# Kernel tuning notes

Measured on AMD Instinct MI355X. Metric: run time of the kernel, lower is better.

## Reference

```python
"""One inference step (prompt group + sample group) of a hybrid decoder layer stack.

Each layer: adaLN-modulated residual stream -> ONE combined input projection whose columns are
partitioned between a sliding-window GQA head group (8 q heads / 2 kv heads, head_dim 64,
window 128, learned per-head attention sinks, partial rotary theta=5e5 on the first 16 dims
of each head) and a retention head group (4 heads, dk=dv=128, multi-scale exponential decay,
chunkwise recurrent form, per-head group norm, swish gate) -> concat over head groups ->
ONE output projection -> gated DeepNorm post-LayerNorm residual; then an adaLN-modulated
SwiGLU FFN with the same residual rule: x <- LN(alpha*x + (1+gate)*sublayer(x*(1+scale)+shift)).

Inputs:
  x_prompt (BATCH, SEQ, D_MODEL), x_sample (DEC_BATCH, DEC_SEQ, D_MODEL)
  c_prompt (BATCH, D_MODEL), c_sample (DEC_BATCH, D_MODEL)
  cache_k, cache_v (DEPTH, DEC_BATCH, WINDOW, ATT_KV_HEADS, HEAD_DIM): rotated keys / values of
      positions PAST_LEN-WINDOW .. PAST_LEN-1
  state_ret (DEPTH, DEC_BATCH, RET_HEADS, RET_DK, RET_DV): retention state after PAST_LEN tokens
Outputs (tuple):
  y_prompt (BATCH, SEQ, D_MODEL), y_sample (DEC_BATCH, DEC_SEQ, D_MODEL),
  new_k_prompt, new_v_prompt (DEPTH, BATCH, WINDOW, ATT_KV_HEADS, HEAD_DIM),
  new_ret_prompt (DEPTH, BATCH, RET_HEADS, RET_DK, RET_DV),
  new_k_sample, new_v_sample (DEPTH, DEC_BATCH, WINDOW, ATT_KV_HEADS, HEAD_DIM),
  new_ret_sample (DEPTH, DEC_BATCH, RET_HEADS, RET_DK, RET_DV)
"""
import math
import jax, jax.numpy as jnp
from jax import lax
import numpy as np

D_MODEL = 1024
BATCH = 8
SEQ = 4096
DEPTH = 1
DEC_BATCH = 128
DEC_SEQ = 1
PAST_LEN = 16384

ATT_HEADS = 8
ATT_KV_HEADS = 2
ATT_GROUP = ATT_HEADS // ATT_KV_HEADS
HEAD_DIM = 64
WINDOW = 128
ATT_BLOCK = WINDOW
ROPE_DIMS = HEAD_DIM // 4
ROPE_THETA = 500000.0
RET_HEADS = 4
RET_DK = 128
RET_DV = 128
RET_CHUNK = 128
RET_THETA = 10000.0
ATT_WIDTH = ATT_HEADS * HEAD_DIM
KV_WIDTH = ATT_KV_HEADS * HEAD_DIM
RET_QK_WIDTH = RET_HEADS * RET_DK
RET_WIDTH = RET_HEADS * RET_DV
MIX_WIDTH = ATT_WIDTH + RET_WIDTH
IN_SPLITS = (ATT_WIDTH, KV_WIDTH, KV_WIDTH, RET_QK_WIDTH, RET_QK_WIDTH, RET_WIDTH, RET_WIDTH)
IN_WIDTH = sum(IN_SPLITS)
D_FF = -(-8 * D_MODEL // (3 * 256)) * 256
DEEPNORM_ALPHA = (2 * DEPTH) ** 0.25
DEEPNORM_BETA = (8 * DEPTH) ** -0.25
LN_EPS = 1e-5
GN_EPS = 1e-6


def layer_norm(x, w, b):
    xf = x.astype(jnp.float32)
    mu = jnp.mean(xf, -1, keepdims=True)
    var = jnp.mean(jnp.square(xf - mu), -1, keepdims=True)
    return ((xf - mu) * lax.rsqrt(var + LN_EPS) * w.astype(jnp.float32) + b.astype(jnp.float32)).astype(x.dtype)


def rope(x, pos, n_rot, theta):
    half = n_rot // 2
    inv = theta ** (-jnp.arange(half, dtype=jnp.float32) / half)
    ang = pos.astype(jnp.float32)[:, None] * inv[None, :]
    cos = jnp.cos(ang)[:, None, :]
    sin = jnp.sin(ang)[:, None, :]
    xf = x.astype(jnp.float32)
    x1 = xf[..., :half]
    x2 = xf[..., half:n_rot]
    out = jnp.concatenate([x1 * cos - x2 * sin, x2 * cos + x1 * sin, xf[..., n_rot:]], -1)
    return out.astype(x.dtype)


def ada_mod(c, w_ada, b_ada):
    m = jax.nn.silu(c) @ w_ada + b_ada
    shift, scale, gate = jnp.split(m, 3, axis=-1)
    return shift[:, None, :], scale[:, None, :], gate[:, None, :]


def project_in(h, w_in):
    z = h @ w_in
    return jnp.split(z, np.cumsum(IN_SPLITS)[:-1].tolist(), axis=-1)


def attend(q, k, v, qpos, kpos, sinks):
    s = jnp.einsum('bnqhgd,bnkhd->bnhgqk', q, k).astype(jnp.float32) * (HEAD_DIM ** -0.5)
    dist = qpos[:, :, None] - kpos[:, None, :]
    mask = (dist >= 0) & (dist <= WINDOW) & (kpos[:, None, :] >= 0)
    s = jnp.where(mask[None, :, None, None], s, -jnp.inf)
    sink = sinks.astype(jnp.float32).reshape(ATT_KV_HEADS, ATT_GROUP)[None, None, :, :, None, None]
    m = jnp.maximum(jnp.max(s, -1, keepdims=True), sink)
    p = jnp.exp(s - m)
    w = p / (jnp.sum(p, -1, keepdims=True) + jnp.exp(sink - m))
    o = jnp.einsum('bnhgqk,bnkhd->bnqhgd', w.astype(v.dtype), v)
    B, N, Lq = o.shape[:3]
    return o.reshape(B, N * Lq, ATT_WIDTH)


def retention_log_decay():
    return jnp.log1p(-jnp.exp(jnp.linspace(math.log(1.0 / 32), math.log(1.0 / 512), RET_HEADS))).astype(jnp.float32)


def retention_chunk(S, q, k, v, log_gamma):
    q = q.astype(jnp.float32)
    k = k.astype(jnp.float32)
    v = v.astype(jnp.float32)
    Sf = S.astype(jnp.float32)
    L = q.shape[1]
    idx = jnp.arange(L, dtype=jnp.float32)
    diff = idx[:, None] - idx[None, :]
    decay = jnp.where(diff[None] >= 0, jnp.exp(log_gamma[:, None, None] * jnp.maximum(diff, 0.0)[None]), 0.0)
    scores = jnp.einsum('bihd,bjhd->bhij', q, k) * decay[None]
    o = jnp.einsum('bhij,bjhe->bihe', scores, v)
    q_dec = q * jnp.exp(log_gamma[None, :] * (idx[:, None] + 1.0))[None, :, :, None]
    o = o + jnp.einsum('bihd,bhde->bihe', q_dec, Sf)
    k_dec = k * jnp.exp(log_gamma[None, :] * (L - 1.0 - idx[:, None]))[None, :, :, None]
    S_new = jnp.exp(log_gamma * L)[None, :, None, None] * Sf + jnp.einsum('bjhd,bjhe->bhde', k_dec, v)
    return S_new.astype(S.dtype), o


def retention_output(o, g, gn_w):
    mu = jnp.mean(o, -1, keepdims=True)
    var = jnp.mean(jnp.square(o - mu), -1, keepdims=True)
    n = ((o - mu) * lax.rsqrt(var + GN_EPS)).reshape(o.shape[0], o.shape[1], RET_WIDTH)
    n = n * gn_w.astype(jnp.float32)
    return (jax.nn.silu(g.astype(jnp.float32)) * n).astype(g.dtype)


def split_heads(q, k, v, rq, rk, rv, pos):
    B, L, _ = q.shape
    q = rope(q.reshape(B, L, ATT_HEADS, HEAD_DIM), pos, ROPE_DIMS, ROPE_THETA)
    k = rope(k.reshape(B, L, ATT_KV_HEADS, HEAD_DIM), pos, ROPE_DIMS, ROPE_THETA)
    v = v.reshape(B, L, ATT_KV_HEADS, HEAD_DIM)
    rq = rope(rq.reshape(B, L, RET_HEADS, RET_DK), pos, RET_DK, RET_THETA)
    rk = rope(rk.reshape(B, L, RET_HEADS, RET_DK), pos, RET_DK, RET_THETA) * (RET_DK ** -0.5)
    rv = rv.reshape(B, L, RET_HEADS, RET_DV)
    return q, k, v, rq, rk, rv


def mixer_prompt(h, w_in, sinks, gn_w, w_out):
    B, S, _ = h.shape
    q, k, v, rq, rk, rv, rg = project_in(h, w_in)
    pos = jnp.arange(S, dtype=jnp.int32)
    q, k, v, rq, rk, rv = split_heads(q, k, v, rq, rk, rv, pos)
    nb = S // ATT_BLOCK
    qb = q.reshape(B, nb, ATT_BLOCK, ATT_KV_HEADS, ATT_GROUP, HEAD_DIM)
    kb = k.reshape(B, nb, ATT_BLOCK, ATT_KV_HEADS, HEAD_DIM)
    vb = v.reshape(B, nb, ATT_BLOCK, ATT_KV_HEADS, HEAD_DIM)
    pad = ((0, 0), (1, 0), (0, 0), (0, 0), (0, 0))
    k_band = jnp.concatenate([jnp.pad(kb, pad)[:, :-1], kb], axis=2)
    v_band = jnp.concatenate([jnp.pad(vb, pad)[:, :-1], vb], axis=2)
    qpos = pos.reshape(nb, ATT_BLOCK)
    kpos = (jnp.arange(nb, dtype=jnp.int32)[:, None] - 1) * ATT_BLOCK + jnp.arange(2 * ATT_BLOCK, dtype=jnp.int32)[None, :]
    att = attend(qb, k_band, v_band, qpos, kpos, sinks)
    nc = S // RET_CHUNK
    to_chunks = lambda t: jnp.moveaxis(t.reshape(B, nc, RET_CHUNK, RET_HEADS, t.shape[-1]), 1, 0)
    log_gamma = retention_log_decay()
    S0 = jnp.zeros((B, RET_HEADS, RET_DK, RET_DV), jnp.float32)
    S_fin, o = lax.scan(lambda st, xs: retention_chunk(st, xs[0], xs[1], xs[2], log_gamma), S0,
                        (to_chunks(rq), to_chunks(rk), to_chunks(rv)))
    o = jnp.moveaxis(o, 0, 1).reshape(B, S, RET_HEADS, RET_DV)
    ret = retention_output(o, rg, gn_w)
    y = jnp.concatenate([att, ret], -1) @ w_out
    return y, k[:, S - WINDOW:], v[:, S - WINDOW:], S_fin


def mixer_sample(h, cache_k, cache_v, state, w_in, sinks, gn_w, w_out):
    B, L, _ = h.shape
    q, k, v, rq, rk, rv, rg = project_in(h, w_in)
    pos = PAST_LEN + jnp.arange(L, dtype=jnp.int32)
    q, k, v, rq, rk, rv = split_heads(q, k, v, rq, rk, rv, pos)
    k_all = jnp.concatenate([cache_k.astype(k.dtype), k], axis=1)
    v_all = jnp.concatenate([cache_v.astype(v.dtype), v], axis=1)
    kpos = PAST_LEN - WINDOW + jnp.arange(WINDOW + L, dtype=jnp.int32)
    att = attend(q.reshape(B, 1, L, ATT_KV_HEADS, ATT_GROUP, HEAD_DIM), k_all[:, None], v_all[:, None],
                 pos[None], kpos[None], sinks)
    S_new, o = retention_chunk(state, rq, rk, rv, retention_log_decay())
    ret = retention_output(o, rg, gn_w)
    y = jnp.concatenate([att, ret], -1) @ w_out
    return y, k_all[:, L:], v_all[:, L:], S_new


def swiglu(h, w_up, w_down):
    g, u = jnp.split(h @ w_up, 2, axis=-1)
    return (jax.nn.silu(g) * u) @ w_down


def setup_inputs(seed: int = 0) -> dict:
    key = jax.random.key(seed)
    ks = jax.random.split(key, 24)
    nrm = lambda k, shape, s: jax.random.normal(k, shape, jnp.float32) * s
    D = D_MODEL
    return {
        'x_prompt': nrm(ks[0], (BATCH, SEQ, D), 1.0),
        'x_sample': nrm(ks[1], (DEC_BATCH, DEC_SEQ, D), 1.0),
        'c_prompt': nrm(ks[2], (BATCH, D), 1.0),
        'c_sample': nrm(ks[3], (DEC_BATCH, D), 1.0),
        'cache_k': nrm(ks[4], (DEPTH, DEC_BATCH, WINDOW, ATT_KV_HEADS, HEAD_DIM), 1.0),
        'cache_v': nrm(ks[5], (DEPTH, DEC_BATCH, WINDOW, ATT_KV_HEADS, HEAD_DIM), 1.0),
        'state_ret': nrm(ks[6], (DEPTH, DEC_BATCH, RET_HEADS, RET_DK, RET_DV), 0.5),
        'w_ada_mix': nrm(ks[7], (DEPTH, D, 3 * D), 0.1 * D ** -0.5),
        'b_ada_mix': nrm(ks[8], (DEPTH, 3 * D), 0.01),
        'w_in': nrm(ks[9], (DEPTH, D, IN_WIDTH), D ** -0.5),
        'att_sinks': nrm(ks[10], (DEPTH, ATT_HEADS), 1.0),
        'ret_gn_w': 1.0 + nrm(ks[11], (DEPTH, RET_WIDTH), 0.01),
        'w_out': nrm(ks[12], (DEPTH, MIX_WIDTH, D), DEEPNORM_BETA * MIX_WIDTH ** -0.5),
        'ln1_w': 1.0 + nrm(ks[13], (DEPTH, D), 0.01),
        'ln1_b': nrm(ks[14], (DEPTH, D), 0.01),
        'w_ada_ffn': nrm(ks[15], (DEPTH, D, 3 * D), 0.1 * D ** -0.5),
        'b_ada_ffn': nrm(ks[16], (DEPTH, 3 * D), 0.01),
        'w_up': nrm(ks[17], (DEPTH, D, 2 * D_FF), D ** -0.5),
        'w_down': nrm(ks[18], (DEPTH, D_FF, D), DEEPNORM_BETA * D_FF ** -0.5),
        'ln2_w': 1.0 + nrm(ks[19], (DEPTH, D), 0.01),
        'ln2_b': nrm(ks[20], (DEPTH, D), 0.01),
    }


def reference(x_prompt, x_sample, c_prompt, c_sample, cache_k, cache_v, state_ret,
              w_ada_mix, b_ada_mix, w_in, att_sinks, ret_gn_w, w_out, ln1_w, ln1_b,
              w_ada_ffn, b_ada_ffn, w_up, w_down, ln2_w, ln2_b):
    yp, ys = x_prompt, x_sample
    kp_l, vp_l, sp_l, ks_l, vs_l, ss_l = [], [], [], [], [], []
    for l in range(DEPTH):
        shp, scp, gtp = ada_mod(c_prompt, w_ada_mix[l], b_ada_mix[l])
        shs, scs, gts = ada_mod(c_sample, w_ada_mix[l], b_ada_mix[l])
        mp, kp, vp, sp = mixer_prompt(yp * (1.0 + scp) + shp, w_in[l], att_sinks[l], ret_gn_w[l], w_out[l])
        ms, ks, vs, ss = mixer_sample(ys * (1.0 + scs) + shs, cache_k[l], cache_v[l], state_ret[l],
                                      w_in[l], att_sinks[l], ret_gn_w[l], w_out[l])
        yp = layer_norm(DEEPNORM_ALPHA * yp + (1.0 + gtp) * mp, ln1_w[l], ln1_b[l])
        ys = layer_norm(DEEPNORM_ALPHA * ys + (1.0 + gts) * ms, ln1_w[l], ln1_b[l])
        shp, scp, gtp = ada_mod(c_prompt, w_ada_ffn[l], b_ada_ffn[l])
        shs, scs, gts = ada_mod(c_sample, w_ada_ffn[l], b_ada_ffn[l])
        fp = swiglu(yp * (1.0 + scp) + shp, w_up[l], w_down[l])
        fs = swiglu(ys * (1.0 + scs) + shs, w_up[l], w_down[l])
        yp = layer_norm(DEEPNORM_ALPHA * yp + (1.0 + gtp) * fp, ln2_w[l], ln2_b[l])
        ys = layer_norm(DEEPNORM_ALPHA * ys + (1.0 + gts) * fs, ln2_w[l], ln2_b[l])
        kp_l.append(kp); vp_l.append(vp); sp_l.append(sp)
        ks_l.append(ks); vs_l.append(vs); ss_l.append(ss)
    new_k_prompt = jnp.stack(kp_l, 0)
    new_v_prompt = jnp.stack(vp_l, 0)
    new_ret_prompt = jnp.stack(sp_l, 0)
    new_k_sample = jnp.stack(ks_l, 0)
    new_v_sample = jnp.stack(vs_l, 0)
    new_ret_sample = jnp.stack(ss_l, 0)
    return (yp, ys, new_k_prompt, new_v_prompt, new_ret_prompt, new_k_sample, new_v_sample, new_ret_sample)
```

## Files before the change

### kernel.hip

```cpp
#include <hip/hip_runtime.h>
#include <hip/hip_cooperative_groups.h>
#include <cstdio>
namespace cg = cooperative_groups;

#define LAS __attribute__((address_space(3)))
typedef unsigned short bf16_t;
typedef short bf16x8 __attribute__((ext_vector_type(8)));
typedef float f32x4 __attribute__((ext_vector_type(4)));
typedef unsigned u32x4 __attribute__((ext_vector_type(4)));
typedef unsigned u32x2 __attribute__((ext_vector_type(2)));

constexpr int DM = 1024, SEQ = 4096, NBATCH = 8, TP = NBATCH * SEQ  , NS = 128, TV = TP + NS  , TPAD = TP + 256  ;
constexpr int INW = 2816, DFF = 2816, PAST = 16384;
constexpr float ALPHA = 1.189207115002721f;
constexpr float RK_SCALE = 0.08838834764831845f;
constexpr size_t O_YP = 0, O_YS = (size_t)TP * DM, O_KP = O_YS + (size_t)NS * DM, O_VP = O_KP + 131072, O_RP = O_VP + 131072,
                 O_KS = O_RP + 524288, O_VS = O_KS + 2097152, O_RS = O_VS + 2097152;
constexpr size_t al256(size_t x) { return (x + 255) & ~(size_t)255; }
constexpr size_t WS_WIN = 0;
constexpr size_t WS_WOUT = WS_WIN + (size_t)INW * DM * 2;
constexpr size_t WS_WUP = WS_WOUT + (size_t)DM * DM * 2;
constexpr size_t WS_WDOWN = WS_WUP + (size_t)2 * DFF * DM * 2;
constexpr size_t WS_WADA = WS_WDOWN + (size_t)DM * DFF * 2;
constexpr size_t WS_SC = WS_WADA + (size_t)6144 * DM * 2;
constexpr size_t WS_MOD = WS_SC + (size_t)256 * DM * 2;
constexpr size_t WS_ROPEA = WS_MOD + (size_t)256 * 6144 * 4;
constexpr size_t WS_ROPER = al256(WS_ROPEA + (size_t)4097 * 16 * 4);
constexpr size_t WS_STAT1 = al256(WS_ROPER + (size_t)4097 * 128 * 4);
constexpr size_t WS_STAT2 = WS_STAT1 + (size_t)TPAD * 2 * 4;
constexpr size_t WS_H = al256(WS_STAT2 + (size_t)TPAD * 2 * 4);
constexpr size_t WS_Z = WS_H + (size_t)TPAD * DM * 2;
constexpr size_t WS_MIX = WS_Z + (size_t)TPAD * INW * 2;
constexpr size_t WS_SST = WS_MIX + (size_t)TPAD * DM * 2;
constexpr size_t WS_BAR = WS_SST + (size_t)1024 * 16384 * 2;
constexpr size_t WS_END = WS_BAR + 16384;

struct Params {
    const float *x_prompt, *x_sample, *c_prompt, *c_sample, *cache_k, *cache_v, *state_ret, *w_ada_mix, *b_ada_mix, *w_in, *att_sinks, *ret_gn_w, *w_out,
        *ln1_w, *ln1_b, *w_ada_ffn, *b_ada_ffn, *w_up, *w_down, *ln2_w, *ln2_b;
    float* out; unsigned char* ws;
};

__device__ __forceinline__ unsigned cvt_pk_bf16(float lo, float hi) { unsigned r; asm volatile("v_cvt_pk_bf16_f32 %0, %1, %2" : "=v"(r) : "v"(lo), "v"(hi)); return r; }
__device__ __forceinline__ float bf2f(bf16_t b) { return __uint_as_float(((unsigned)b) << 16); }
__device__ __forceinline__ bf16_t f2bf(float f) { return (bf16_t)(cvt_pk_bf16(f, 0.f) & 0xffffu); }
__device__ __forceinline__ float bflo(unsigned u) { return __uint_as_float(u << 16); }
__device__ __forceinline__ float bfhi(unsigned u) { return __uint_as_float(u & 0xffff0000u); }
__device__ __forceinline__ float silu_f(float v) { return v / (1.f + __expf(-v)); }
__device__ __forceinline__ float log_gamma(int h) {
    return h == 0 ? -0.0317486983145803f : (h == 1 ? -0.012479111952334388f : (h == 2 ? -0.004933717393740471f : -0.0019550348358033506f));
}
__device__ __forceinline__ int att_dim(int p) { if (p >= 16) return p; const int g = p >> 3, j = p & 7; return j < 4 ? 4 * g + j : 8 + 4 * g + (j - 4); }
__device__ __forceinline__ int ret_dim(int p) { const int g = p >> 3, j = p & 7; return j < 4 ? 4 * g + j : 64 + 4 * g + (j - 4); }
__device__ __forceinline__ int in_col(int P) {
    if (P < 640) return (P & ~63) + att_dim(P & 63);
    if (P >= 768 && P < 1792) { const int p = (P - 768) & 127; return P - p + ret_dim(p); }
    return P;
}
__device__ __forceinline__ int up_col(int P) { const int pn = P >> 8, q = P & 255; return q < 128 ? pn * 128 + q : DFF + pn * 128 + (q - 128); }

namespace pg8 {
constexpr int BM = 256, BK = 64, HALF = 128, HTB = HALF * BK * 2, STAGE_BYTES = 8 * HTB, NXCD = 8, WGM = 8;
__device__ __forceinline__ int lds_byte(int r, int c) { const int st = (r >> 4) * 2 + (c >> 5), rr = r & 15, cc = c & 31, ob = rr * 64 + cc * 2; return st * 1024 + (ob ^ (((ob >> 9) & 1) << 5)); }
__device__ __forceinline__ void stage_rc(int b, int& R, int& C) { const int st = b / 1024, sb = b % 1024, swz = sb ^ (((sb >> 9) & 1) << 5); R = (st >> 1) * 16 + swz / 64; C = (st & 1) * 32 + (swz % 64) / 2; }
__device__ __forceinline__ int perm32(int rho) { const int n = rho >> 4, i = rho & 15; return 8 * (i >> 2) + 4 * n + (i & 3); }
struct Unit { int pm, pn; };
struct Gemm { const bf16_t* A; const bf16_t* Bt; int M, N, K; };
struct StaticOrder {
    int nM, nN, nwg, G, c;
    __device__ void init(int M, int N, int G_, int c_) { nM = M / BM; nN = N / BM; nwg = nM * nN; G = G_; c = c_; }
    __device__ bool next(int i, Unit& u) const {
        const long L = (long)i * G + c; if (L >= nwg) return false;
        int wgid = (int)L; { const int q = nwg / NXCD, r = nwg % NXCD, xcd = wgid % NXCD, off = wgid / NXCD; wgid = (xcd < r ? xcd * (q + 1) : r * (q + 1) + (xcd - r) * q) + off; }
        const int nig = WGM * nN, gid = wgid / nig, fm = gid * WGM, gsz = (nM - fm) < WGM ? (nM - fm) : WGM;
        u.pm = fm + ((wgid % nig) % gsz); u.pn = (wgid % nig) / gsz; return true;
    }
};

template <class Epi, class Sched>
__device__ __forceinline__ void gemm_phase(LAS unsigned char* lds, const Gemm g, const Sched& S, const Epi& E) {
    const int tid = threadIdx.x, wid = __builtin_amdgcn_readfirstlane(tid >> 6), lane = tid & 63, wr = wid >> 2, wc = wid & 3, fr = lane & 15, fq = lane >> 4;
    const int K = g.K, nt = K / BK;
    unsigned voffA[2], voffB[2];
#pragma unroll
    for (int i = 0; i < 2; ++i) { int R, C; stage_rc(tid * 16 + i * 8192, R, C); const int Rb = Epi::PERM ? ((R & ~31) + perm32(R & 31)) : R;
        voffA[i] = (unsigned)(R * K + C) * 2u; voffB[i] = (unsigned)(Rb * K + C) * 2u; }
    const size_t kstep = (size_t)(BK * 2);
    const size_t hstep = (size_t)HALF * K * 2;
    const size_t tstep = 2 * hstep;
    const unsigned ldsw = (unsigned)wid * 1024u;
    const int aoff = lds_byte(wr * 64 + fr, fq * 8), boff = lds_byte(wc * 32 + fr, fq * 8);
#define PG8_SA(b, h) (((b) * 2 + (h)) * HTB)
#define PG8_SB(b, h) ((4 + (b) * 2 + (h)) * HTB)
#define PG8_STAGE(bufoff, gbase, voff) do { _Pragma("unroll") for (int _i = 0; _i < 2; ++_i) \
        __builtin_amdgcn_global_load_lds((const unsigned*)((const char*)(gbase) + (voff)[_i]), (LAS unsigned*)(lds + (bufoff) + ldsw + _i * 8192), 16, 0, 0); } while (0)
#define PG8_LDA(dst, b, h) do { _Pragma("unroll") for (int m = 0; m < 4; ++m) _Pragma("unroll") for (int k = 0; k < 2; ++k) dst[m][k] = *(const LAS bf16x8*)(lds + PG8_SA(b, h) + aoff + m * 2048 + k * 1024); } while (0)
#define PG8_LDB(dst, b, h) do { _Pragma("unroll") for (int n = 0; n < 2; ++n) _Pragma("unroll") for (int k = 0; k < 2; ++k) dst[n][k] = *(const LAS bf16x8*)(lds + PG8_SB(b, h) + boff + n * 2048 + k * 1024); } while (0)
#define PG8_MMA(ai, bj, At, Bt) do { __builtin_amdgcn_s_setprio(1); _Pragma("unroll") for (int m = 0; m < 4; ++m) _Pragma("unroll") for (int n = 0; n < 2; ++n) _Pragma("unroll") for (int k = 0; k < 2; ++k) \
        acc[ai][bj][m][n] = __builtin_amdgcn_mfma_f32_16x16x32_bf16(Bt[n][k], At[m][k], acc[ai][bj][m][n], 0, 0, 0); __builtin_amdgcn_s_setprio(0); } while (0)
#define PG8_WAIT_V(n) asm volatile("s_waitcnt vmcnt(" #n ")" ::: "memory")
#define PG8_WAIT_L(n) asm volatile("s_waitcnt lgkmcnt(" #n ")" ::: "memory")
#define PG8_BAR __builtin_amdgcn_s_barrier()
#define PG8_SCHED __builtin_amdgcn_sched_barrier(0)
    Unit cur, nxt; int ui = 0;
    if (!S.next(0, cur)) return;
    f32x4 acc[2][2][4][2];
#pragma unroll
    for (int a = 0; a < 2; ++a)
#pragma unroll
        for (int b = 0; b < 2; ++b)
#pragma unroll
            for (int m = 0; m < 4; ++m)
#pragma unroll
                for (int n = 0; n < 2; ++n) acc[a][b][m][n] = (f32x4){0.f, 0.f, 0.f, 0.f};
    bf16x8 At[4][2], B0[2][2], B1[2][2];
    const char* cA = (const char*)g.A + (size_t)cur.pm * tstep; const char* cB = (const char*)g.Bt + (size_t)cur.pn * tstep;
    PG8_STAGE(PG8_SB(0, 0), cB, voffB); PG8_STAGE(PG8_SA(0, 0), cA, voffA); PG8_STAGE(PG8_SB(0, 1), cB + hstep, voffB); PG8_STAGE(PG8_SA(0, 1), cA + hstep, voffA);
    if (wr == 1) PG8_BAR;
    PG8_WAIT_V(4); PG8_BAR;
    PG8_STAGE(PG8_SB(1, 0), cB + kstep, voffB); PG8_STAGE(PG8_SA(1, 0), cA + kstep, voffA); PG8_STAGE(PG8_SB(1, 1), cB + hstep + kstep, voffB);
    PG8_WAIT_V(6); PG8_BAR;
    for (;;) {
        const bool has_next = S.next(ui + 1, nxt);
        const char* nA = has_next ? (const char*)g.A + (size_t)nxt.pm * tstep : cA; const char* nB = has_next ? (const char*)g.Bt + (size_t)nxt.pn * tstep : cB;
        for (int t = 0; t < nt; t += 2) {
            const bool last = (t == nt - 2);
            const char* a1 = cA + (size_t)(t + 1) * kstep;
            const char* a2 = last ? nA : cA + (size_t)(t + 2) * kstep; const char* b2 = last ? nB : cB + (size_t)(t + 2) * kstep;
            const char* a3 = a2 + kstep; const char* b3 = b2 + kstep;
            PG8_LDB(B0, 0, 0); PG8_SCHED; PG8_LDA(At, 0, 0); PG8_STAGE(PG8_SA(1, 1), a1 + hstep, voffA);
            PG8_WAIT_L(8); PG8_BAR; PG8_WAIT_L(0); PG8_MMA(0, 0, At, B0); PG8_BAR; PG8_SCHED;
            PG8_LDB(B1, 0, 1); PG8_STAGE(PG8_SB(0, 0), b2, voffB);
            PG8_BAR; PG8_WAIT_L(0); PG8_MMA(0, 1, At, B1); PG8_BAR;
            PG8_LDA(At, 0, 1); PG8_STAGE(PG8_SA(0, 0), a2, voffA);
            PG8_BAR; PG8_WAIT_L(0); PG8_MMA(1, 0, At, B0); PG8_BAR; PG8_SCHED;
            PG8_STAGE(PG8_SB(0, 1), b2 + hstep, voffB);
            PG8_WAIT_V(6); PG8_BAR; PG8_MMA(1, 1, At, B1); PG8_BAR;
            PG8_LDB(B0, 1, 0); PG8_SCHED; PG8_LDA(At, 1, 0); PG8_STAGE(PG8_SA(0, 1), a2 + hstep, voffA);
            PG8_WAIT_L(8); PG8_BAR; PG8_WAIT_L(0); PG8_MMA(0, 0, At, B0); PG8_BAR; PG8_SCHED;
            PG8_LDB(B1, 1, 1); PG8_STAGE(PG8_SB(1, 0), b3, voffB);
            PG8_BAR; PG8_WAIT_L(0); PG8_MMA(0, 1, At, B1); PG8_BAR;
            PG8_LDA(At, 1, 1); PG8_STAGE(PG8_SA(1, 0), a3, voffA);
            PG8_BAR; PG8_WAIT_L(0); PG8_MMA(1, 0, At, B0); PG8_BAR; PG8_SCHED;
            PG8_STAGE(PG8_SB(1, 1), b3 + hstep, voffB);
            PG8_WAIT_V(6); PG8_BAR; PG8_MMA(1, 1, At, B1); PG8_BAR;
        }
        E(acc, cur, wr, wc, fr, fq);
        if (!has_next) break;
#pragma unroll
        for (int a = 0; a < 2; ++a)
#pragma unroll
            for (int b = 0; b < 2; ++b)
#pragma unroll
                for (int m = 0; m < 4; ++m)
#pragma unroll
                    for (int n = 0; n < 2; ++n) acc[a][b][m][n] = (f32x4){0.f, 0.f, 0.f, 0.f};
        cur = nxt; cA = nA; cB = nB; ++ui;
    }
    PG8_WAIT_V(0);
    if (wr == 0) PG8_BAR;
    PG8_BAR;
#undef PG8_SA
#undef PG8_SB
#undef PG8_STAGE
#undef PG8_LDA
#undef PG8_LDB
#undef PG8_MMA
#undef PG8_WAIT_V
#undef PG8_WAIT_L
#undef PG8_BAR
#undef PG8_SCHED
}
}
using pg8::Unit;

struct EpiAda {
    static constexpr bool PERM = false;
    float* mod; const float* b_mix; const float* b_ffn;
    __device__ __forceinline__ void operator()(const f32x4 (&acc)[2][2][4][2], const Unit& u, int wr, int wc, int fr, int fq) const {
#pragma unroll
        for (int ai = 0; ai < 2; ++ai)
#pragma unroll
            for (int m = 0; m < 4; ++m) {
                const int r = u.pm * 256 + ai * 128 + wr * 64 + m * 16 + fr;
#pragma unroll
                for (int bj = 0; bj < 2; ++bj)
#pragma unroll
                    for (int n = 0; n < 2; ++n) {
                        const int c = u.pn * 256 + bj * 128 + wc * 32 + n * 16 + fq * 4;
                        const f32x4 bv = c < 3072 ? *(const f32x4*)(b_mix + c) : *(const f32x4*)(b_ffn + c - 3072);
                        *(f32x4*)(mod + (size_t)r * 6144 + c) = acc[ai][bj][m][n] + bv;
                    }
            }
    }
};

struct EpiIn {
    static constexpr bool PERM = true;
    bf16_t* Z; const float* ropeA; const float* ropeR; float* out;
    __device__ __forceinline__ void operator()(const f32x4 (&acc)[2][2][4][2], const Unit& u, int wr, int wc, int fr, int fq) const {
#pragma unroll
        for (int bj = 0; bj < 2; ++bj) {
            const int cb128 = u.pn * 256 + bj * 128;
            const int cb = cb128 + wc * 32 + fq * 8;
            const int region = cb128 < 512 ? 0 : (cb128 < 640 ? 1 : (cb128 < 768 ? 2 : (cb128 < 1280 ? 3 : (cb128 < 1792 ? 4 : 5))));
#pragma unroll
            for (int ai = 0; ai < 2; ++ai)
#pragma unroll
                for (int m = 0; m < 4; ++m) {
                    const int r0 = u.pm * 256 + ai * 128 + wr * 64 + m * 16;
                    if (r0 >= TV) continue;
                    const int r = r0 + fr;
                    const int pos = r < TP ? (r & 4095) : 4096;
                    f32x4 v0 = acc[ai][bj][m][0], v1 = acc[ai][bj][m][1];
                    if (region <= 1) {
                        const int p = cb & 63;
                        if (p < 16) {
                            const int grp = p >> 3;
                            const f32x4 cs = *(const f32x4*)(ropeA + pos * 16 + 4 * grp), sn = *(const f32x4*)(ropeA + pos * 16 + 8 + 4 * grp);
                            const f32x4 a = v0 * cs - v1 * sn, b = v1 * cs + v0 * sn; v0 = a; v1 = b;
                        }
                    } else if (region == 3 || region == 4) {
                        const int g = (cb & 127) >> 3;
                        const f32x4 cs = *(const f32x4*)(ropeR + pos * 128 + 4 * g), sn = *(const f32x4*)(ropeR + pos * 128 + 64 + 4 * g);
                        f32x4 a = v0 * cs - v1 * sn, b = v1 * cs + v0 * sn;
                        if (region == 4) { a *= RK_SCALE; b *= RK_SCALE; }
                        v0 = a; v1 = b;
                    }
                    u32x4 pk; pk[0] = cvt_pk_bf16(v0[0], v0[1]); pk[1] = cvt_pk_bf16(v0[2], v0[3]); pk[2] = cvt_pk_bf16(v1[0], v1[1]); pk[3] = cvt_pk_bf16(v1[2], v1[3]);
                    *(u32x4*)(Z + (size_t)r * INW + cb) = pk;
                    if (region == 1 || region == 2) {
                        const int kvh = (cb >> 6) & 1, p = cb & 63;
                        int d0 = p, d1 = p + 4;
                        if (region == 1 && p < 16) { const int grp = p >> 3; d0 = 4 * grp; d1 = 8 + 4 * grp; }
                        float* dst = nullptr;
                        if (r < TP) { if (pos >= SEQ - 128) dst = out + (region == 1 ? O_KP : O_VP) + ((size_t)((r >> 12) * 128 + (pos - (SEQ - 128))) * 2 + kvh) * 64; }
                        else dst = out + (region == 1 ? O_KS : O_VS) + ((size_t)((r - TP) * 128 + 127) * 2 + kvh) * 64;
                        if (dst) { *(f32x4*)(dst + d0) = v0; *(f32x4*)(dst + d1) = v1; }
                    }
                }
        }
    }
};

struct EpiRes {
    static constexpr bool PERM = false;
    const float* baseP; const float* baseS; float* R; const float* mod; int gate_off; float* stat;
    __device__ __forceinline__ void operator()(const f32x4 (&acc)[2][2][4][2], const Unit& u, int wr, int wc, int fr, int fq) const {
#pragma unroll
        for (int ai = 0; ai < 2; ++ai)
#pragma unroll
            for (int m = 0; m < 4; ++m) {
                const int r0 = u.pm * 256 + ai * 128 + wr * 64 + m * 16;
                if (r0 >= TV) continue;
                const int r = r0 + fr;
                const int mrow = r < TP ? 128 + (r >> 12) : r - TP;
                const float* gate = mod + (size_t)mrow * 6144 + gate_off;
                const float* base = r < TP ? baseP + (size_t)r * DM : baseS + (size_t)(r - TP) * DM;
                float s = 0.f, ss = 0.f;
#pragma unroll
                for (int bj = 0; bj < 2; ++bj)
#pragma unroll
                    for (int n = 0; n < 2; ++n) {
                        const int c = u.pn * 256 + bj * 128 + wc * 32 + n * 16 + fq * 4;
                        const f32x4 xv = *(const f32x4*)(base + c), gv = *(const f32x4*)(gate + c);
                        const f32x4 res = ALPHA * xv + (1.f + gv) * acc[ai][bj][m][n];
                        *(f32x4*)(R + (size_t)r * DM + c) = res;
                        s += res[0] + res[1] + res[2] + res[3];
                        ss += res[0] * res[0] + res[1] * res[1] + res[2] * res[2] + res[3] * res[3];
                    }
                s += __shfl_xor(s, 16); ss += __shfl_xor(ss, 16);
                s += __shfl_xor(s, 32); ss += __shfl_xor(ss, 32);
                if (fq == 0) { atomicAdd(stat + 2 * r, s); atomicAdd(stat + 2 * r + 1, ss); }
            }
    }
};

struct EpiUp {
    static constexpr bool PERM = true;
    bf16_t* F;
    __device__ __forceinline__ void operator()(const f32x4 (&acc)[2][2][4][2], const Unit& u, int wr, int wc, int fr, int fq) const {
#pragma unroll
        for (int ai = 0; ai < 2; ++ai)
#pragma unroll
            for (int m = 0; m < 4; ++m) {
                const int r0 = u.pm * 256 + ai * 128 + wr * 64 + m * 16;
                if (r0 >= TV) continue;
                const int r = r0 + fr;
                float f[8];
#pragma unroll
                for (int n = 0; n < 2; ++n)
#pragma unroll
                    for (int i = 0; i < 4; ++i) { const float g = acc[ai][0][m][n][i]; f[n * 4 + i] = silu_f(g) * acc[ai][1][m][n][i]; }
                u32x4 pk; pk[0] = cvt_pk_bf16(f[0], f[1]); pk[1] = cvt_pk_bf16(f[2], f[3]); pk[2] = cvt_pk_bf16(f[4], f[5]); pk[3] = cvt_pk_bf16(f[6], f[7]);
                *(u32x4*)(F + (size_t)r * DFF + u.pn * 128 + wc * 32 + fq * 8) = pk;
            }
    }
};

__device__ void phase_prep(const Params& p, unsigned char* shm) {
    const int tid = threadIdx.x;
    bf16_t* tile = (bf16_t*)shm;
    for (int tt = blockIdx.x; tt < 1152; tt += gridDim.x) {
        const float* src; bf16_t* dst; int ld, K, mode, t;
        if (tt < 176) { t = tt; src = p.w_in; ld = INW; K = DM; dst = (bf16_t*)(p.ws + WS_WIN); mode = 1; }
        else if (tt < 240) { t = tt - 176; src = p.w_out; ld = DM; K = DM; dst = (bf16_t*)(p.ws + WS_WOUT); mode = 0; }
        else if (tt < 592) { t = tt - 240; src = p.w_up; ld = 2 * DFF; K = DM; dst = (bf16_t*)(p.ws + WS_WUP); mode = 2; }
        else if (tt < 768) { t = tt - 592; src = p.w_down; ld = DM; K = DFF; dst = (bf16_t*)(p.ws + WS_WDOWN); mode = 0; }
        else if (tt < 960) { t = tt - 768; src = p.w_ada_mix; ld = 3072; K = DM; dst = (bf16_t*)(p.ws + WS_WADA); mode = 0; }
        else { t = tt - 960; src = p.w_ada_ffn; ld = 3072; K = DM; dst = (bf16_t*)(p.ws + WS_WADA) + (size_t)3072 * DM; mode = 0; }
        const int nkt = K / 256, rt = t / nkt, kt = t % nkt;
        const int P = rt * 64 + (tid & 63);
        const int L = mode == 1 ? in_col(P) : (mode == 2 ? up_col(P) : P);
        const float* sp = src + (size_t)(kt * 256 + (tid >> 6)) * ld + L;
#pragma unroll
        for (int i = 0; i < 32; ++i) tile[(tid & 63) * 264 + (tid >> 6) + 8 * i] = f2bf(sp[(size_t)(8 * i) * ld]);
        __syncthreads();
        { const int pr = tid >> 3, kc = tid & 7;
#pragma unroll
          for (int j = 0; j < 4; ++j) *(u32x4*)(dst + (size_t)(rt * 64 + pr) * K + kt * 256 + (kc + 8 * j) * 8) = *(const u32x4*)(tile + pr * 264 + (kc + 8 * j) * 8); }
        __syncthreads();
    }
    const int gt = blockIdx.x * 512 + tid, gs = gridDim.x * 512;
    bf16_t* sc = (bf16_t*)(p.ws + WS_SC);
    for (int i = gt; i < 256 * DM; i += gs) { const int r = i >> 10, k = i & 1023; float v = 0.f; if (r < 128) v = silu_f(p.c_sample[r * DM + k]); else if (r < 136) v = silu_f(p.c_prompt[(r - 128) * DM + k]); sc[i] = f2bf(v); }
    float* st = (float*)(p.ws + WS_STAT1);
    for (int i = gt; i < TPAD * 4; i += gs) st[i] = 0.f;
    float* ra = (float*)(p.ws + WS_ROPEA); float* rr = (float*)(p.ws + WS_ROPER);
    for (int i = gt; i < 4097 * 72; i += gs) {
        const int pos = i / 72, f = i % 72;
        const double pv = pos < 4096 ? (double)pos : (double)PAST;
        const double inv = f < 8 ? exp(-13.122363377404328 * (double)f / 8.0) : exp(-9.210340371976184 * (double)(f - 8) / 64.0);
        const double ang = pv * inv;
        const double kk = rint(ang * 0.15915494309189535);
        const float red = (float)(ang - kk * 6.283185307179586);
        const float cs = cosf(red), sn = sinf(red);
        if (f < 8) { ra[pos * 16 + f] = cs; ra[pos * 16 + 8 + f] = sn; } else { rr[pos * 128 + (f - 8)] = cs; rr[pos * 128 + 64 + (f - 8)] = sn; }
    }
}

__device__ void phase_modulate(const Params& p) {
    const float* mod = (const float*)(p.ws + WS_MOD); bf16_t* H = (bf16_t*)(p.ws + WS_H);
    const int gt = blockIdx.x * 512 + threadIdx.x, gs = gridDim.x * 512;
    for (int i = gt; i < TV * 128; i += gs) {
        const int r = i >> 7, c = (i & 127) * 8;
        const float* xr = r < TP ? p.x_prompt + (size_t)r * DM : p.x_sample + (size_t)(r - TP) * DM;
        const int mrow = r < TP ? 128 + (r >> 12) : r - TP;
        const float* sh = mod + (size_t)mrow * 6144; const float* scl = sh + 1024;
        const f32x4 x0 = *(const f32x4*)(xr + c), x1 = *(const f32x4*)(xr + c + 4);
        const f32x4 h0 = x0 * (1.f + *(const f32x4*)(scl + c)) + *(const f32x4*)(sh + c), h1 = x1 * (1.f + *(const f32x4*)(scl + c + 4)) + *(const f32x4*)(sh + c + 4);
        u32x4 pk; pk[0] = cvt_pk_bf16(h0[0], h0[1]); pk[1] = cvt_pk_bf16(h0[2], h0[3]); pk[2] = cvt_pk_bf16(h1[0], h1[1]); pk[3] = cvt_pk_bf16(h1[2], h1[3]);
        *(u32x4*)(H + (size_t)r * DM + c) = pk;
    }
}

__device__ void attn_item(const Params& p, unsigned char* shm, int item) {
    const int tid = threadIdx.x, wid = tid >> 6, lane = tid & 63, lr = lane & 15, g = lane >> 4;
    const int b = item >> 6, kvh = (item >> 5) & 1, n = item & 31;
    const bf16_t* Z = (const bf16_t*)(p.ws + WS_Z); bf16_t* MIX = (bf16_t*)(p.ws + WS_MIX);
    bf16_t* Ks = (bf16_t*)shm;
    bf16_t* VT = Ks + 256 * 72;
    {
        const int key = tid >> 1, hf = tid & 1;
        const bool valid = (n > 0) || (key >= 128);
        const size_t row = (size_t)b * SEQ + (size_t)(n - 1) * 128 + key;
        const bf16_t* kp = Z + row * INW + 512 + kvh * 64 + hf * 32; const bf16_t* vp = Z + row * INW + 640 + kvh * 64 + hf * 32;
#pragma unroll
        for (int c = 0; c < 4; ++c) {
            u32x4 kv = (u32x4){0u, 0u, 0u, 0u}, vv = (u32x4){0u, 0u, 0u, 0u};
            if (valid) { kv = *(const u32x4*)(kp + c * 8); vv = *(const u32x4*)(vp + c * 8); }
            *(u32x4*)(Ks + key * 72 + hf * 32 + c * 8) = kv;
#pragma unroll
            for (int e = 0; e < 4; ++e) { const int d = hf * 32 + c * 8 + 2 * e; VT[d * 264 + key] = (bf16_t)(vv[e] & 0xffffu); VT[(d + 1) * 264 + key] = (bf16_t)(vv[e] >> 16); }
        }
    }
    __syncthreads();
    for (int qt = 0; qt < 4; ++qt) {
        const int T = wid * 4 + qt, hq = T >> 3, tq = T & 7, t0 = tq * 16, head = kvh * 4 + hq;
        const size_t qrow = (size_t)b * SEQ + (size_t)n * 128 + t0 + lr;
        bf16x8 Qf[2];
#pragma unroll
        for (int kk = 0; kk < 2; ++kk) Qf[kk] = *(const bf16x8*)(Z + qrow * INW + head * 64 + kk * 32 + g * 8);
        const int kt0 = tq < 6 ? tq : 6;
        f32x4 S[10];
#pragma unroll
        for (int jt = 0; jt < 10; ++jt) {
            S[jt] = (f32x4){0.f, 0.f, 0.f, 0.f};
#pragma unroll
            for (int kk = 0; kk < 2; ++kk) {
                const bf16x8 Kf = *(const bf16x8*)(Ks + (16 * (kt0 + jt) + lr) * 72 + kk * 32 + g * 8);
                S[jt] = __builtin_amdgcn_mfma_f32_16x16x32_bf16(Kf, Qf[kk], S[jt], 0, 0, 0);
            }
        }
        const float sink = p.att_sinks[head];
        const int t = t0 + lr;
        float mx = sink;
#pragma unroll
        for (int jt = 0; jt < 10; ++jt)
#pragma unroll
            for (int r = 0; r < 4; ++r) {
                const int i = 16 * (kt0 + jt) + 4 * g + r, dist = 128 + t - i;
                const bool ok = dist >= 0 && dist <= 128 && (n > 0 || i >= 128);
                const float s = ok ? S[jt][r] * 0.125f : -INFINITY;
                S[jt][r] = s; mx = fmaxf(mx, s);
            }
        mx = fmaxf(mx, __shfl_xor(mx, 16)); mx = fmaxf(mx, __shfl_xor(mx, 32));
        float sum = 0.f;
#pragma unroll
        for (int jt = 0; jt < 10; ++jt)
#pragma unroll
            for (int r = 0; r < 4; ++r) { const float e = __expf(S[jt][r] - mx); S[jt][r] = e; sum += e; }
        sum += __shfl_xor(sum, 16); sum += __shfl_xor(sum, 32);
        const float inv = 1.f / (sum + __expf(sink - mx));
        f32x4 O[4];
#pragma unroll
        for (int dt = 0; dt < 4; ++dt) O[dt] = (f32x4){0.f, 0.f, 0.f, 0.f};
#pragma unroll
        for (int jp = 0; jp < 5; ++jp) {
            u32x4 pu; pu[0] = cvt_pk_bf16(S[2 * jp][0] * inv, S[2 * jp][1] * inv); pu[1] = cvt_pk_bf16(S[2 * jp][2] * inv, S[2 * jp][3] * inv);
            pu[2] = cvt_pk_bf16(S[2 * jp + 1][0] * inv, S[2 * jp + 1][1] * inv); pu[3] = cvt_pk_bf16(S[2 * jp + 1][2] * inv, S[2 * jp + 1][3] * inv);
            const bf16x8 Pf = __builtin_bit_cast(bf16x8, pu);
#pragma unroll
            for (int dt = 0; dt < 4; ++dt) {
                const bf16_t* vr = VT + (16 * dt + lr) * 264 + 16 * (kt0 + 2 * jp) + 4 * g;
                const u32x2 a0 = *(const u32x2*)vr, a1 = *(const u32x2*)(vr + 16);
                u32x4 au; au[0] = a0[0]; au[1] = a0[1]; au[2] = a1[0]; au[3] = a1[1];
                O[dt] = __builtin_amdgcn_mfma_f32_16x16x32_bf16(__builtin_bit_cast(bf16x8, au), Pf, O[dt], 0, 0, 0);
            }
        }
#pragma unroll
        for (int dt = 0; dt < 4; ++dt) {
            u32x2 o; o[0] = cvt_pk_bf16(O[dt][0], O[dt][1]); o[1] = cvt_pk_bf16(O[dt][2], O[dt][3]);
            *(u32x2*)(MIX + qrow * DM + head * 64 + 16 * dt + 4 * g) = o;
        }
    }
    __syncthreads();
}

__device__ void retu_item(const Params& p, unsigned char* shm, int item) {
    const int tid = threadIdx.x, wid = tid >> 6, lane = tid & 63, lr = lane & 15, g = lane >> 4;
    const int b = item >> 7, h = (item >> 5) & 3, c = item & 31;
    const bf16_t* Z = (const bf16_t*)(p.ws + WS_Z); float* UT = (float*)(p.ws + WS_H);
    bf16_t* KT = (bf16_t*)shm;
    bf16_t* VT = KT + 128 * 136;
    const float lg = log_gamma(h);
    {
        const int j = tid >> 2, q = tid & 3;
        const size_t row = (size_t)b * SEQ + (size_t)c * 128 + j;
        const float dec = __expf(lg * (float)(127 - j));
        const bf16_t* kp = Z + row * INW + 1280 + h * 128 + q * 32; const bf16_t* vp = Z + row * INW + 1792 + h * 128 + q * 32;
#pragma unroll
        for (int cc = 0; cc < 4; ++cc) {
            const u32x4 kv = *(const u32x4*)(kp + cc * 8), vv = *(const u32x4*)(vp + cc * 8);
#pragma unroll
            for (int e = 0; e < 4; ++e) {
                const int d = q * 32 + cc * 8 + 2 * e;
                KT[d * 136 + j] = f2bf(bflo(kv[e]) * dec); KT[(d + 1) * 136 + j] = f2bf(bfhi(kv[e]) * dec);
                VT[d * 136 + j] = (bf16_t)(vv[e] & 0xffffu); VT[(d + 1) * 136 + j] = (bf16_t)(vv[e] >> 16);
            }
        }
    }
    __syncthreads();
    f32x4 acc[8];
#pragma unroll
    for (int dt = 0; dt < 8; ++dt) acc[dt] = (f32x4){0.f, 0.f, 0.f, 0.f};
#pragma unroll
    for (int kk = 0; kk < 4; ++kk) {
        const bf16x8 Bf = *(const bf16x8*)(VT + (16 * wid + lr) * 136 + kk * 32 + g * 8);
#pragma unroll
        for (int dt = 0; dt < 8; ++dt) {
            const bf16x8 Af = *(const bf16x8*)(KT + (16 * dt + lr) * 136 + kk * 32 + g * 8);
            acc[dt] = __builtin_amdgcn_mfma_f32_16x16x32_bf16(Af, Bf, acc[dt], 0, 0, 0);
        }
    }
    float* up = UT + (size_t)item * 16384 + (size_t)(16 * wid + lr) * 128;
#pragma unroll
    for (int dt = 0; dt < 8; ++dt) *(f32x4*)(up + 16 * dt + 4 * g) = acc[dt];
    __syncthreads();
}

__device__ void phase_scan(const Params& p) {
    const float* UT = (const float*)(p.ws + WS_H); bf16_t* SST = (bf16_t*)(p.ws + WS_SST);
    const int gt = blockIdx.x * 512 + threadIdx.x, gs = gridDim.x * 512;
    for (int i = gt; i < 32 * 16384; i += gs) {
        const int bh = i >> 14, ed = i & 16383, e = ed >> 7, d = ed & 127, h = bh & 3;
        const float gL = __expf(log_gamma(h) * 128.f);
        float s = 0.f;
        const float* up = UT + (size_t)bh * 32 * 16384 + ed; bf16_t* sp = SST + (size_t)bh * 32 * 16384 + ed;
#pragma unroll 8
        for (int c = 0; c < 32; ++c) { const float uv = up[(size_t)c * 16384]; sp[(size_t)c * 16384] = f2bf(s); s = gL * s + uv; }
        p.out[O_RP + ((size_t)bh * 128 + ret_dim(d)) * 128 + e] = s;
    }
}

__device__ void reto_item(const Params& p, unsigned char* shm, int item) {
    const int tid = threadIdx.x, wid = tid >> 6, lane = tid & 63, lr = lane & 15, g = lane >> 4;
    const int b = item >> 7, h = (item >> 5) & 3, c = item & 31;
    const bf16_t* Z = (const bf16_t*)(p.ws + WS_Z); const bf16_t* SST = (const bf16_t*)(p.ws + WS_SST); bf16_t* MIX = (bf16_t*)(p.ws + WS_MIX);
    bf16_t* Ks = (bf16_t*)shm;
    bf16_t* VT = Ks + 128 * 136;
    bf16_t* Ss = VT + 128 * 136;
    const float lg = log_gamma(h);
    const size_t row0 = (size_t)b * SEQ + (size_t)c * 128;
    {
        const int j = tid >> 2, q = tid & 3;
        const bf16_t* kp = Z + (row0 + j) * INW + 1280 + h * 128 + q * 32; const bf16_t* vp = Z + (row0 + j) * INW + 1792 + h * 128 + q * 32;
        const bf16_t* sp = SST + (size_t)item * 16384 + j * 128 + q * 32;
#pragma unroll
        for (int cc = 0; cc < 4; ++cc) {
            const u32x4 kv = *(const u32x4*)(kp + cc * 8), vv = *(const u32x4*)(vp + cc * 8), sv = *(const u32x4*)(sp + cc * 8);
            *(u32x4*)(Ks + j * 136 + q * 32 + cc * 8) = kv;
            *(u32x4*)(Ss + j * 136 + q * 32 + cc * 8) = sv;
#pragma unroll
            for (int e = 0; e < 4; ++e) { const int d = q * 32 + cc * 8 + 2 * e; VT[d * 136 + j] = (bf16_t)(vv[e] & 0xffffu); VT[(d + 1) * 136 + j] = (bf16_t)(vv[e] >> 16); }
        }
    }
    __syncthreads();
    const size_t qrow = row0 + 16 * wid + lr;
    bf16x8 Qf[4];
#pragma unroll
    for (int kk = 0; kk < 4; ++kk) Qf[kk] = *(const bf16x8*)(Z + qrow * INW + 768 + h * 128 + kk * 32 + g * 8);
    f32x4 S[8];
#pragma unroll
    for (int jt = 0; jt < 8; ++jt) {
        S[jt] = (f32x4){0.f, 0.f, 0.f, 0.f};
        if (jt <= wid) {
#pragma unroll
            for (int kk = 0; kk < 4; ++kk) {
                const bf16x8 Kf = *(const bf16x8*)(Ks + (16 * jt + lr) * 136 + kk * 32 + g * 8);
                S[jt] = __builtin_amdgcn_mfma_f32_16x16x32_bf16(Kf, Qf[kk], S[jt], 0, 0, 0);
            }
        }
    }
    const int it = 16 * wid + lr;
#pragma unroll
    for (int jt = 0; jt < 8; ++jt)
#pragma unroll
        for (int r = 0; r < 4; ++r) { const int j = 16 * jt + 4 * g + r; S[jt][r] = (j <= it) ? S[jt][r] * __expf(lg * (float)(it - j)) : 0.f; }
    f32x4 O1[8], O2[8];
#pragma unroll
    for (int et = 0; et < 8; ++et) { O1[et] = (f32x4){0.f, 0.f, 0.f, 0.f}; O2[et] = (f32x4){0.f, 0.f, 0.f, 0.f}; }
#pragma unroll
    for (int jp = 0; jp < 4; ++jp) {
        if (2 * jp <= wid) {
            u32x4 pu; pu[0] = cvt_pk_bf16(S[2 * jp][0], S[2 * jp][1]); pu[1] = cvt_pk_bf16(S[2 * jp][2], S[2 * jp][3]);
            pu[2] = cvt_pk_bf16(S[2 * jp + 1][0], S[2 * jp + 1][1]); pu[3] = cvt_pk_bf16(S[2 * jp + 1][2], S[2 * jp + 1][3]);
            const bf16x8 Pf = __builtin_bit_cast(bf16x8, pu);
#pragma unroll
            for (int et = 0; et < 8; ++et) {
                const bf16_t* vr = VT + (16 * et + lr) * 136 + 32 * jp + 4 * g;
                const u32x2 a0 = *(const u32x2*)vr, a1 = *(const u32x2*)(vr + 16);
                u32x4 au; au[0] = a0[0]; au[1] = a0[1]; au[2] = a1[0]; au[3] = a1[1];
                O1[et] = __builtin_amdgcn_mfma_f32_16x16x32_bf16(__builtin_bit_cast(bf16x8, au), Pf, O1[et], 0, 0, 0);
            }
        }
    }
#pragma unroll
    for (int kk = 0; kk < 4; ++kk)
#pragma unroll
        for (int et = 0; et < 8; ++et) {
            const bf16x8 Sf = *(const bf16x8*)(Ss + (16 * et + lr) * 136 + kk * 32 + g * 8);
            O2[et] = __builtin_amdgcn_mfma_f32_16x16x32_bf16(Sf, Qf[kk], O2[et], 0, 0, 0);
        }
    const float qd = __expf(lg * (float)(it + 1));
    float sum = 0.f;
#pragma unroll
    for (int et = 0; et < 8; ++et)
#pragma unroll
        for (int r = 0; r < 4; ++r) { const float o = O1[et][r] + qd * O2[et][r]; O1[et][r] = o; sum += o; }
    sum += __shfl_xor(sum, 16); sum += __shfl_xor(sum, 32);
    const float mu = sum * (1.f / 128.f);
    float vs = 0.f;
#pragma unroll
    for (int et = 0; et < 8; ++et)
#pragma unroll
        for (int r = 0; r < 4; ++r) { const float dlt = O1[et][r] - mu; vs += dlt * dlt; }
    vs += __shfl_xor(vs, 16); vs += __shfl_xor(vs, 32);
    const float rstd = rsqrtf(vs * (1.f / 128.f) + 1e-6f);
#pragma unroll
    for (int et = 0; et < 8; ++et) {
        const int e = 16 * et + 4 * g;
        const u32x2 gz = *(const u32x2*)(Z + qrow * INW + 2304 + h * 128 + e);
        const f32x4 gw = *(const f32x4*)(p.ret_gn_w + h * 128 + e);
        const float r0 = (O1[et][0] - mu) * rstd * gw[0] * silu_f(bflo(gz[0])), r1 = (O1[et][1] - mu) * rstd * gw[1] * silu_f(bfhi(gz[0]));
        const float r2 = (O1[et][2] - mu) * rstd * gw[2] * silu_f(bflo(gz[1])), r3 = (O1[et][3] - mu) * rstd * gw[3] * silu_f(bfhi(gz[1]));
        u32x2 o; o[0] = cvt_pk_bf16(r0, r1); o[1] = cvt_pk_bf16(r2, r3);
        *(u32x2*)(MIX + qrow * DM + 512 + h * 128 + e) = o;
    }
    __syncthreads();
}

__device__ void sample_att(const Params& p, unsigned char* shm, int b) {
    const int tid = threadIdx.x, wid = tid >> 6, lane = tid & 63;
    const bf16_t* zrow = (const bf16_t*)(p.ws + WS_Z) + (size_t)(TP + b) * INW; bf16_t* mixrow = (bf16_t*)(p.ws + WS_MIX) + (size_t)(TP + b) * DM;
    float* sm = (float*)shm;
    float* qn = sm;
    float* kn = qn + 512;
    float* vn = kn + 128;
    float* scs = vn + 128;
    { const int hh = tid >> 6, pp = tid & 63; qn[hh * 64 + att_dim(pp)] = bf2f(zrow[tid]); }
    if (tid < 128) { const int hh = tid >> 6, pp = tid & 63; kn[hh * 64 + att_dim(pp)] = bf2f(zrow[512 + tid]); vn[tid] = bf2f(zrow[640 + tid]); }
    __syncthreads();
    const float* ck = p.cache_k + (size_t)b * 128 * 128; const float* cv = p.cache_v + (size_t)b * 128 * 128;
#pragma unroll
    for (int itr = 0; itr < 2; ++itr) {
        const int idx = tid + 512 * itr, hd = idx >> 7, w = idx & 127, kvh = hd >> 2;
        const float* kr = ck + (w * 2 + kvh) * 64; const float* qr = qn + hd * 64;
        float s = 0.f;
#pragma unroll
        for (int d = 0; d < 64; d += 4) { const f32x4 kv = *(const f32x4*)(kr + d); s += qr[d] * kv[0] + qr[d + 1] * kv[1] + qr[d + 2] * kv[2] + qr[d + 3] * kv[3]; }
        scs[hd * 132 + w] = s * 0.125f;
    }
    if (tid < 8) { const int kvh = tid >> 2; float s = 0.f; for (int d = 0; d < 64; ++d) s += qn[tid * 64 + d] * kn[kvh * 64 + d]; scs[tid * 132 + 128] = s * 0.125f; }
    __syncthreads();
    {
        const float sink = p.att_sinks[wid];
        const float s0 = scs[wid * 132 + lane], s1 = scs[wid * 132 + 64 + lane], s2 = lane == 0 ? scs[wid * 132 + 128] : -INFINITY;
        float mx = fmaxf(fmaxf(s0, s1), fmaxf(s2, sink));
#pragma unroll
        for (int o = 32; o >= 1; o >>= 1) mx = fmaxf(mx, __shfl_xor(mx, o));
        const float e0 = __expf(s0 - mx), e1 = __expf(s1 - mx), e2 = lane == 0 ? __expf(s2 - mx) : 0.f;
        float sum = e0 + e1 + e2;
#pragma unroll
        for (int o = 32; o >= 1; o >>= 1) sum += __shfl_xor(sum, o);
        const float inv = 1.f / (sum + __expf(sink - mx));
        scs[wid * 132 + lane] = e0 * inv; scs[wid * 132 + 64 + lane] = e1 * inv; if (lane == 0) scs[wid * 132 + 128] = e2 * inv;
    }
    __syncthreads();
    {
        const int hd = tid >> 6, d = tid & 63, kvh = hd >> 2;
        float o = scs[hd * 132 + 128] * vn[kvh * 64 + d];
#pragma unroll 16
        for (int w = 0; w < 128; ++w) o += scs[hd * 132 + w] * cv[(w * 2 + kvh) * 64 + d];
        mixrow[hd * 64 + d] = f2bf(o);
    }
    for (int i = tid; i < 127 * 32; i += 512) {
        *(f32x4*)(p.out + O_KS + (size_t)b * 16384 + i * 4) = *(const f32x4*)(ck + 128 + i * 4);
        *(f32x4*)(p.out + O_VS + (size_t)b * 16384 + i * 4) = *(const f32x4*)(cv + 128 + i * 4);
    }
    __syncthreads();
}
__device__ void sample_ret(const Params& p, unsigned char* shm, int item) {
    const int tid = threadIdx.x, b = item >> 2, h = item & 3;
    const bf16_t* zrow = (const bf16_t*)(p.ws + WS_Z) + (size_t)(TP + b) * INW; bf16_t* mixrow = (bf16_t*)(p.ws + WS_MIX) + (size_t)(TP + b) * DM;
    float* sm = (float*)shm;
    float* rqn = sm;
    float* rkn = rqn + 128;
    float* red = rkn + 128;
    float* qkp = red + 512;
    float* ov = qkp + 4;
    if (tid < 128) { const int dn = ret_dim(tid); rqn[dn] = bf2f(zrow[768 + h * 128 + tid]); rkn[dn] = bf2f(zrow[1280 + h * 128 + tid]); }
    __syncthreads();
    const float gm = __expf(log_gamma(h));
    const int e = tid & 127, dq = tid >> 7;
    const float* sp = p.state_ret + ((size_t)(b * 4 + h) * 128 + dq * 32) * 128 + e;
    float* so = p.out + O_RS + ((size_t)(b * 4 + h) * 128 + dq * 32) * 128 + e;
    const float ve = bf2f(zrow[1792 + h * 128 + e]);
    float sv[32];
#pragma unroll
    for (int d = 0; d < 32; ++d) sv[d] = sp[d * 128];
    float part = 0.f, qk = 0.f;
#pragma unroll
    for (int d = 0; d < 32; ++d) { const float qd = rqn[dq * 32 + d], kd = rkn[dq * 32 + d]; part += qd * sv[d]; qk += qd * kd; so[d * 128] = gm * sv[d] + kd * ve; }
    red[dq * 128 + e] = part; if (e == 0) qkp[dq] = qk;
    __syncthreads();
    if (tid < 128) ov[tid] = (qkp[0] + qkp[1] + qkp[2] + qkp[3]) * ve + gm * (red[e] + red[128 + e] + red[256 + e] + red[384 + e]);
    __syncthreads();
    if (tid < 64) {
        const float o0 = ov[tid], o1 = ov[tid + 64];
        float sum = o0 + o1;
#pragma unroll
        for (int o = 32; o >= 1; o >>= 1) sum += __shfl_xor(sum, o);
        const float mu = sum * (1.f / 128.f);
        float vs = (o0 - mu) * (o0 - mu) + (o1 - mu) * (o1 - mu);
#pragma unroll
        for (int o = 32; o >= 1; o >>= 1) vs += __shfl_xor(vs, o);
        const float rstd = rsqrtf(vs * (1.f / 128.f) + 1e-6f);
#pragma unroll
        for (int k = 0; k < 2; ++k) { const int ee = tid + 64 * k; const float gz = bf2f(zrow[2304 + h * 128 + ee]);
            mixrow[512 + h * 128 + ee] = f2bf(((k ? o1 : o0) - mu) * rstd * p.ret_gn_w[h * 128 + ee] * silu_f(gz)); }
    }
    __syncthreads();
}

template <int NB>
__device__ __forceinline__ void sg_mma(const bf16_t* arow, const bf16_t* b0, const bf16_t* b1, int K, f32x4& acc0, f32x4& acc1) {
#pragma unroll 8
    for (int k = 0; k < K; k += 32) {
        const bf16x8 a = *(const bf16x8*)(arow + k);
        const bf16x8 w0 = *(const bf16x8*)(b0 + k);
        acc0 = __builtin_amdgcn_mfma_f32_16x16x32_bf16(w0, a, acc0, 0, 0, 0);
        if (NB == 2) { const bf16x8 w1 = *(const bf16x8*)(b1 + k); acc1 = __builtin_amdgcn_mfma_f32_16x16x32_bf16(w1, a, acc1, 0, 0, 0); }
    }
}
__device__ void sg_res(const Params& p, int item, const bf16_t* A, const bf16_t* Bt, int K, const float* base, int gate_off, float* stat) {
    const int tid = threadIdx.x, wid = tid >> 6, lane = tid & 63, lr = lane & 15, g = lane >> 4;
    const int n0 = item * 16, m = 16 * wid + lr;
    f32x4 acc = (f32x4){0.f, 0.f, 0.f, 0.f}, dummy = acc;
    sg_mma<1>(A + (size_t)(TP + m) * K + 8 * g, Bt + (size_t)(n0 + lr) * K + 8 * g, nullptr, K, acc, dummy);
    const int c = n0 + 4 * g;
    const float* gate = (const float*)(p.ws + WS_MOD) + (size_t)m * 6144 + gate_off;
    const f32x4 xv = *(const f32x4*)(base + (size_t)m * DM + c), gv = *(const f32x4*)(gate + c);
    const f32x4 res = ALPHA * xv + (1.f + gv) * acc;
    *(f32x4*)(p.out + O_YS + (size_t)m * DM + c) = res;
    float s = res[0] + res[1] + res[2] + res[3], ss = res[0] * res[0] + res[1] * res[1] + res[2] * res[2] + res[3] * res[3];
    s += __shfl_xor(s, 16); ss += __shfl_xor(ss, 16); s += __shfl_xor(s, 32); ss += __shfl_xor(ss, 32);
    if (g == 0) { atomicAdd(stat + 2 * (TP + m), s); atomicAdd(stat + 2 * (TP + m) + 1, ss); }
}
__device__ void sg_up(const Params& p, int item) {
    const int tid = threadIdx.x, wid = tid >> 6, lane = tid & 63, lr = lane & 15, g = lane >> 4;
    const int n0 = item * 16, m = 16 * wid + lr, pn = n0 >> 7, off = n0 & 127;
    const bf16_t* A = (const bf16_t*)(p.ws + WS_H); const bf16_t* Bt = (const bf16_t*)(p.ws + WS_WUP);
    f32x4 ag = (f32x4){0.f, 0.f, 0.f, 0.f}, au = ag;
    sg_mma<2>(A + (size_t)(TP + m) * DM + 8 * g, Bt + (size_t)(256 * pn + off + lr) * DM + 8 * g, Bt + (size_t)(256 * pn + 128 + off + lr) * DM + 8 * g, DM, ag, au);
    u32x2 o; o[0] = cvt_pk_bf16(silu_f(ag[0]) * au[0], silu_f(ag[1]) * au[1]); o[1] = cvt_pk_bf16(silu_f(ag[2]) * au[2], silu_f(ag[3]) * au[3]);
    *(u32x2*)((bf16_t*)(p.ws + WS_Z) + (size_t)(TP + m) * DFF + n0 + 4 * g) = o;
}

__device__ void phase_ln1(const Params& p) {
    const float* mod = (const float*)(p.ws + WS_MOD); const float* stat = (const float*)(p.ws + WS_STAT1); bf16_t* H = (bf16_t*)(p.ws + WS_H);
    const int gt = blockIdx.x * 512 + threadIdx.x, gs = gridDim.x * 512;
    for (int i = gt; i < TV * 128; i += gs) {
        const int r = i >> 7, c = (i & 127) * 8;
        float* yr = p.out + (size_t)r * DM + c;
        const float mu = stat[2 * r] * (1.f / 1024.f), var = stat[2 * r + 1] * (1.f / 1024.f) - mu * mu, rstd = rsqrtf(fmaxf(var, 0.f) + 1e-5f);
        const int mrow = r < TP ? 128 + (r >> 12) : r - TP;
        const float* sh = mod + (size_t)mrow * 6144 + 3072 + c; const float* scl = sh + 1024;
        f32x4 y0 = *(const f32x4*)yr, y1 = *(const f32x4*)(yr + 4);
        y0 = (y0 - mu) * rstd * *(const f32x4*)(p.ln1_w + c) + *(const f32x4*)(p.ln1_b + c);
        y1 = (y1 - mu) * rstd * *(const f32x4*)(p.ln1_w + c + 4) + *(const f32x4*)(p.ln1_b + c + 4);
        *(f32x4*)yr = y0; *(f32x4*)(yr + 4) = y1;
        const f32x4 h0 = y0 * (1.f + *(const f32x4*)scl) + *(const f32x4*)sh, h1 = y1 * (1.f + *(const f32x4*)(scl + 4)) + *(const f32x4*)(sh + 4);
        u32x4 pk; pk[0] = cvt_pk_bf16(h0[0], h0[1]); pk[1] = cvt_pk_bf16(h0[2], h0[3]); pk[2] = cvt_pk_bf16(h1[0], h1[1]); pk[3] = cvt_pk_bf16(h1[2], h1[3]);
        *(u32x4*)(H + (size_t)r * DM + c) = pk;
    }
}
__device__ void phase_ln2(const Params& p) {
    const float* stat = (const float*)(p.ws + WS_STAT2);
    const int gt = blockIdx.x * 512 + threadIdx.x, gs = gridDim.x * 512;
    for (int i = gt; i < TV * 128; i += gs) {
        const int r = i >> 7, c = (i & 127) * 8;
        float* yr = p.out + (size_t)r * DM + c;
        const float mu = stat[2 * r] * (1.f / 1024.f), var = stat[2 * r + 1] * (1.f / 1024.f) - mu * mu, rstd = rsqrtf(fmaxf(var, 0.f) + 1e-5f);
        f32x4 y0 = *(const f32x4*)yr, y1 = *(const f32x4*)(yr + 4);
        y0 = (y0 - mu) * rstd * *(const f32x4*)(p.ln2_w + c) + *(const f32x4*)(p.ln2_b + c);
        y1 = (y1 - mu) * rstd * *(const f32x4*)(p.ln2_w + c + 4) + *(const f32x4*)(p.ln2_b + c + 4);
        *(f32x4*)yr = y0; *(f32x4*)(yr + 4) = y1;
    }
}

#define XB_TMO      128
#define XB_XCNT(j)  (256  + 64 * (j))
#define XB_XSUB(j)  (1280 + 64 * (j))
#define XB_XGEN(j)  (2304 + 64 * (j))
#define XB_TOP      3328
#define XB_TOPGEN   3392
#define XCD_BAR_WORDS 3456
#define XB_SPIN_CAP (1u << 18)
__device__ __forceinline__ unsigned xb_ld(unsigned* p)              { return __hip_atomic_load(p, __ATOMIC_RELAXED, __HIP_MEMORY_SCOPE_AGENT); }
__device__ __forceinline__ unsigned xb_add(unsigned* p, unsigned v) { return __hip_atomic_fetch_add(p, v, __ATOMIC_RELAXED, __HIP_MEMORY_SCOPE_AGENT); }
__device__ __forceinline__ unsigned xb_xcc_id() { return (unsigned)__builtin_amdgcn_s_getreg((3 << 11) | 20) & 0xFu; }
#define XB_SPIN(cond, bar) do { unsigned _sp = 0; while (cond) { __builtin_amdgcn_s_sleep(1); \
    if ((++_sp & 255u) == 0u) { if (xb_ld(&(bar)[XB_TMO])) break; if (_sp > XB_SPIN_CAP) { atomicAdd(&(bar)[XB_TMO], 1u); break; } } } } while (0)
struct XcdBarrier { unsigned* bar; unsigned x; volatile LAS unsigned* st; };
__device__ __forceinline__ XcdBarrier xcd_barrier_post(unsigned* bar, volatile LAS unsigned* st) {
    XcdBarrier b; b.bar = bar; b.x = xb_xcc_id(); b.st = st;
    if (threadIdx.x == 0) (void)xb_add(&bar[XB_XCNT(b.x)], 1u);
    return b;
}
__device__ __forceinline__ void xcd_barrier_complete(unsigned* bar, unsigned x, unsigned& nloc, unsigned& nx) {
    const unsigned G = gridDim.x * gridDim.y * gridDim.z;
    unsigned sum, cnt, mine, sp = 0u;
    for (;;) {
        sum = 0u; cnt = 0u; mine = 0u;
#pragma unroll
        for (unsigned j = 0; j < 16; ++j) { const unsigned c = xb_ld(&bar[XB_XCNT(j)]); sum += c; cnt += (c > 0u) ? 1u : 0u; mine = (j == x) ? c : mine; }
        if (sum == G) break;
        __builtin_amdgcn_s_sleep(1);
        if ((++sp & 255u) == 0u) { if (xb_ld(&bar[XB_TMO])) break; if (sp > XB_SPIN_CAP) { atomicAdd(&bar[XB_TMO], 1u); break; } }
    }
    nloc = mine > 0u ? mine : 1u; nx = cnt > 0u ? cnt : 1u;
}
__device__ __forceinline__ void xcd_barrier(const XcdBarrier& b) {
    asm volatile("s_waitcnt vmcnt(0)" ::: "memory");
    __syncthreads();
    if (threadIdx.x == 0) {
        unsigned* bar = b.bar;
        __builtin_amdgcn_s_waitcnt(0);
        unsigned nloc = b.st[0], nx = b.st[1];
        if (nloc == 0u) { xcd_barrier_complete(bar, b.x, nloc, nx); b.st[0] = nloc; b.st[1] = nx; }
        const unsigned old = xb_add(&bar[XB_XSUB(b.x)], 1u);
        const unsigned gen = old / nloc;
        if (old + 1u == (gen + 1u) * nloc) {
            __builtin_amdgcn_fence(__ATOMIC_RELEASE, "agent");
            asm volatile("s_waitcnt vmcnt(0)" ::: "memory");
            const unsigned og = xb_add(&bar[XB_TOP], 1u);
            const unsigned tg = og / nx;
            if (og + 1u == (tg + 1u) * nx) xb_add(&bar[XB_TOPGEN], 1u);
            else XB_SPIN(xb_ld(&bar[XB_TOPGEN]) == tg, bar);
            __builtin_amdgcn_fence(__ATOMIC_ACQUIRE, "agent");
            xb_add(&bar[XB_XGEN(b.x)], 1u);
            asm volatile("s_waitcnt vmcnt(0)" ::: "memory");
        } else {
            XB_SPIN(xb_ld(&bar[XB_XGEN(b.x)]) == gen, bar);
            __builtin_amdgcn_fence(__ATOMIC_ACQUIRE, "agent");
            asm volatile("s_waitcnt vmcnt(0)" ::: "memory");
        }
    }
    __syncthreads();
}

typedef __attribute__((address_space(4))) const unsigned char* kptr_t;
__device__ __forceinline__ Params load_params() {
#if defined(__HIP_DEVICE_COMPILE__)
    kptr_t k = (kptr_t)__builtin_amdgcn_kernarg_segment_ptr();
    asm volatile("" : "+s"(k));
    Params r;
    __builtin_memcpy(&r, (const __attribute__((address_space(4))) void*)k, sizeof(Params));
    return r;
#else
    return Params{};
#endif
}
__global__ void __launch_bounds__(512, 2) fwd(Params p_arg, int ph_lo, int ph_hi, int coop) {
    extern __shared__ __attribute__((aligned(16))) unsigned char shm[];
    cg::grid_group grid = cg::this_grid();
    LAS unsigned char* lds = (LAS unsigned char*)shm;
    const int G = gridDim.x, bid = blockIdx.x;
    volatile LAS unsigned* bst = (volatile LAS unsigned*)(lds + 131072);
    if (threadIdx.x < 4) bst[threadIdx.x] = 0u;
    __syncthreads();
    (void)xcd_barrier_post((unsigned*)(p_arg.ws + WS_BAR), bst);
    if (coop > 1) grid.sync();
#define GSYNC() do { XcdBarrier xb_; xb_.bar = (unsigned*)(load_params().ws + WS_BAR); xb_.x = xb_xcc_id(); xb_.st = (volatile LAS unsigned*)((LAS unsigned char*)shm + 131072); xcd_barrier(xb_); } while (0)
#ifndef ONLY
#define ONLY -1
#endif
#ifndef REP_PH
#define REP_PH -1
#endif
#ifndef REP_SYNC
#define REP_SYNC 0
#endif
#define PH_BEGIN(n) if ((ONLY < 0 || ONLY == n) && ph_lo <= n && n < ph_hi) { if (n > ph_lo && coop) GSYNC(); for (int rep_ = 0; rep_ < (REP_PH == n ? 2 : 1); ++rep_) { if (rep_) GSYNC(); const Params p = load_params();
#define PH_END } }
    for (int i_ = 0; i_ < REP_SYNC; ++i_) GSYNC();
    PH_BEGIN(0) phase_prep(p, shm); PH_END
    PH_BEGIN(1) { pg8::Gemm g{(const bf16_t*)(p.ws + WS_SC), (const bf16_t*)(p.ws + WS_WADA), 256, 6144, DM}; pg8::StaticOrder S; S.init(g.M, g.N, G, bid);
                  EpiAda E{(float*)(p.ws + WS_MOD), p.b_ada_mix, p.b_ada_ffn}; pg8::gemm_phase(lds, g, S, E); } PH_END
    PH_BEGIN(2) phase_modulate(p); PH_END
    PH_BEGIN(3) { pg8::Gemm g{(const bf16_t*)(p.ws + WS_H), (const bf16_t*)(p.ws + WS_WIN), TPAD, INW, DM}; pg8::StaticOrder S; S.init(g.M, g.N, G, bid);
                  EpiIn E{(bf16_t*)(p.ws + WS_Z), (const float*)(p.ws + WS_ROPEA), (const float*)(p.ws + WS_ROPER), p.out}; pg8::gemm_phase(lds, g, S, E); } PH_END
    PH_BEGIN(4) { for (int it = bid; it < 1024; it += G) retu_item(p, shm, it); for (int it = bid; it < 512; it += G) attn_item(p, shm, it); for (int it = G - 1 - bid; it < 512; it += G) sample_ret(p, shm, it); for (int it = bid; it < 128; it += G) sample_att(p, shm, it); } PH_END
    PH_BEGIN(5) phase_scan(p); PH_END
    PH_BEGIN(6) for (int it = bid; it < 1024; it += G) reto_item(p, shm, it); PH_END
    PH_BEGIN(7) { for (int it = G - 1 - bid; it < 64; it += G) sg_res(p, it, (const bf16_t*)(p.ws + WS_MIX), (const bf16_t*)(p.ws + WS_WOUT), DM, p.x_sample, 2048, (float*)(p.ws + WS_STAT1));
                  pg8::Gemm g{(const bf16_t*)(p.ws + WS_MIX), (const bf16_t*)(p.ws + WS_WOUT), TP, DM, DM}; pg8::StaticOrder S; S.init(g.M, g.N, G, bid);
                  EpiRes E{p.x_prompt, p.x_sample, p.out, (const float*)(p.ws + WS_MOD), 2048, (float*)(p.ws + WS_STAT1)}; pg8::gemm_phase(lds, g, S, E); } PH_END
    PH_BEGIN(8) phase_ln1(p); PH_END
    PH_BEGIN(9) { for (int it = G - 1 - bid; it < 176; it += G) sg_up(p, it);
                  pg8::Gemm g{(const bf16_t*)(p.ws + WS_H), (const bf16_t*)(p.ws + WS_WUP), TP, 2 * DFF, DM}; pg8::StaticOrder S; S.init(g.M, g.N, G, bid);
                  EpiUp E{(bf16_t*)(p.ws + WS_Z)}; pg8::gemm_phase(lds, g, S, E); } PH_END
    PH_BEGIN(10) { for (int it = G - 1 - bid; it < 64; it += G) sg_res(p, it, (const bf16_t*)(p.ws + WS_Z), (const bf16_t*)(p.ws + WS_WDOWN), DFF, p.out + O_YS, 3072 + 2048, (float*)(p.ws + WS_STAT2));
                   pg8::Gemm g{(const bf16_t*)(p.ws + WS_Z), (const bf16_t*)(p.ws + WS_WDOWN), TP, DM, DFF}; pg8::StaticOrder S; S.init(g.M, g.N, G, bid);
                   EpiRes E{p.out + O_YP, p.out + O_YS, p.out, (const float*)(p.ws + WS_MOD), 3072 + 2048, (float*)(p.ws + WS_STAT2)}; pg8::gemm_phase(lds, g, S, E); } PH_END
    PH_BEGIN(11) phase_ln2(p); PH_END
}

extern "C" void kernel_launch(void* const* d_in, const int* in_sizes, int n_in, void* d_out, int out_size, void* d_ws, size_t ws_size, hipStream_t stream) {
    constexpr int LDS_BYTES = 131072 + 64;
    static int grid = 0;
    if (!grid) {
        int dev = 0, cus = 0, per_cu = 0;
        (void)hipGetDevice(&dev);
        (void)hipDeviceGetAttribute(&cus, hipDeviceAttributeMultiprocessorCount, dev);
        (void)hipFuncSetAttribute((const void*)fwd, hipFuncAttributeMaxDynamicSharedMemorySize, LDS_BYTES);
        (void)hipOccupancyMaxActiveBlocksPerMultiprocessor(&per_cu, (const void*)fwd, 512, LDS_BYTES);
        grid = cus > 0 ? cus : 256;
        if (ws_size < WS_END) fprintf(stderr, "kernel_launch: workspace too small: %zu < %zu\n", ws_size, (size_t)WS_END);
        fprintf(stderr, "kernel_launch: cus %d per_cu %d grid %d ws %zu need %zu\n", cus, per_cu, grid, ws_size, (size_t)WS_END);
    }
    Params p{};
    const float** f = (const float**)&p;
    for (int i = 0; i < 21; ++i) f[i] = (const float*)d_in[i];
    p.out = (float*)d_out; p.ws = (unsigned char*)d_ws;
#ifndef MULTI_LAUNCH
    (void)hipMemsetAsync((unsigned char*)d_ws + WS_BAR, 0, 16384, stream);
    int lo = 0, hi = 12, coop = 1;
    void* args[] = {&p, &lo, &hi, &coop};
    hipError_t e = hipLaunchCooperativeKernel((const void*)fwd, dim3(grid), dim3(512), args, LDS_BYTES, stream);
    if (e != hipSuccess) fprintf(stderr, "cooperative launch failed: %s (grid %d)\n", hipGetErrorString(e), grid);
#else
    for (int ph = 0; ph < 12; ++ph) hipLaunchKernelGGL(fwd, dim3(grid), dim3(512), LDS_BYTES, stream, p, ph, ph + 1, 0);
#endif
}
```

Before: 1.476 ms.

## Fuse post-LayerNorm into residual GEMM epilogues via cross-block row counters

The residual GEMM epilogues now accumulate row statistics, then spin-wait on per-row-tile atomic counters until all column tiles for those rows have contributed. Each block then applies the LayerNorm and the next adaLN modulation in place, which removes the separate LN1/LN2 passes, their grid barriers and the extra re-read of the residual stream. The intermediate LN1 output is stored as bf16 in workspace. The change also overlaps weight conversion with the adaLN GEMM, vectorizes the scan and modulation loops, and adds barrier alignment for the epilogues. It risks deadlock if the tiles of one row are not co-resident, which is guarded only by a timeout, and adds spin-wait stalls.

Result: faster. 1.305 ms (-11.6%).

```diff
diff --git a/kernel.hip b/kernel.hip
--- a/kernel.hip
+++ b/kernel.hip
@@ -33,7 +33,8 @@
 constexpr size_t WS_MIX = WS_Z + (size_t)TPAD * INW * 2;
 constexpr size_t WS_SST = WS_MIX + (size_t)TPAD * DM * 2;
 constexpr size_t WS_BAR = WS_SST + (size_t)1024 * 16384 * 2;
-constexpr size_t WS_END = WS_BAR + 16384;
+constexpr size_t WS_CNT = WS_BAR + 16384;
+constexpr size_t WS_END = WS_CNT + 528 * 64;
 
 struct Params {
     const float *x_prompt, *x_sample, *c_prompt, *c_sample, *cache_k, *cache_v, *state_ret, *w_ada_mix, *b_ada_mix, *w_in, *att_sinks, *ret_gn_w, *w_out,
@@ -145,6 +146,7 @@
             PG8_STAGE(PG8_SB(1, 1), b3 + hstep, voffB);
             PG8_WAIT_V(6); PG8_BAR; PG8_MMA(1, 1, At, B1); PG8_BAR;
         }
+        if constexpr (Epi::ALIGNED) { if (wr == 0) PG8_BAR; }
         E(acc, cur, wr, wc, fr, fq);
         if (!has_next) break;
 #pragma unroll
@@ -156,9 +158,10 @@
 #pragma unroll
                     for (int n = 0; n < 2; ++n) acc[a][b][m][n] = (f32x4){0.f, 0.f, 0.f, 0.f};
         cur = nxt; cA = nA; cB = nB; ++ui;
+        if constexpr (Epi::ALIGNED) { if (wr == 1) PG8_BAR; }
     }
     PG8_WAIT_V(0);
-    if (wr == 0) PG8_BAR;
+    if constexpr (!Epi::ALIGNED) { if (wr == 0) PG8_BAR; }
     PG8_BAR;
 #undef PG8_SA
 #undef PG8_SB
@@ -175,7 +178,7 @@
 using pg8::Unit;
 
 struct EpiAda {
-    static constexpr bool PERM = false;
+    static constexpr bool PERM = false, ALIGNED = false;
     float* mod; const float* b_mix; const float* b_ffn;
     __device__ __forceinline__ void operator()(const f32x4 (&acc)[2][2][4][2], const Unit& u, int wr, int wc, int fr, int fq) const {
 #pragma unroll
@@ -196,7 +199,7 @@
 };
 
 struct EpiIn {
-    static constexpr bool PERM = true;
+    static constexpr bool PERM = true, ALIGNED = true;
     bf16_t* Z; const float* ropeA; const float* ropeR; float* out;
     __device__ __forceinline__ void operator()(const f32x4 (&acc)[2][2][4][2], const Unit& u, int wr, int wc, int fr, int fq) const {
 #pragma unroll
@@ -243,41 +246,89 @@
     }
 };
 
-struct EpiRes {
-    static constexpr bool PERM = false;
-    const float* baseP; const float* baseS; float* R; const float* mod; int gate_off; float* stat;
-    __device__ __forceinline__ void operator()(const f32x4 (&acc)[2][2][4][2], const Unit& u, int wr, int wc, int fr, int fq) const {
+__device__ __forceinline__ void wait_ge(unsigned* pc, unsigned target, unsigned* tmo) {
+    unsigned sp = 0;
+    while (__hip_atomic_load(pc, __ATOMIC_RELAXED, __HIP_MEMORY_SCOPE_AGENT) < target) {
+        __builtin_amdgcn_s_sleep(1);
+        if ((++sp & 1023u) == 0u) { if (__hip_atomic_load(tmo, __ATOMIC_RELAXED, __HIP_MEMORY_SCOPE_AGENT) != 0u) break;
+                                    if (sp > (1u << 21)) { __hip_atomic_store(tmo, 1u, __ATOMIC_RELAXED, __HIP_MEMORY_SCOPE_AGENT); break; } }
+    }
+}
+template <bool BASE_BF16, bool OUT_BF16>
+struct EpiLn {
+    static constexpr bool PERM = false, ALIGNED = true;
+    const void* base; void* Y; const float* mod; int gate_off; float* stat; unsigned* cnt; const float* lw; const float* lb; bf16_t* H; int h_off; unsigned* tmo;
+    __device__ __forceinline__ void operator()(f32x4 (&acc)[2][2][4][2], const Unit& u, int wr, int wc, int fr, int fq) const {
+        const float* mrow = mod + (size_t)(128 + (u.pm >> 4)) * 6144 + u.pn * 256;
+        const size_t torg = (size_t)u.pm * 256 * DM + u.pn * 256;
+        const float* tbf = (const float*)base + torg; const bf16_t* tbh = (const bf16_t*)base + torg; float* tyf = (float*)Y + torg; bf16_t* tyh = (bf16_t*)Y + torg; float* ts = stat + (size_t)u.pm * 512;
+        const unsigned lo = (unsigned)((wr * 64 + fr) * DM + wc * 32 + fq * 4), lc = (unsigned)(wc * 32 + fq * 4), lrw = (unsigned)(wr * 64 + fr);
+        f32x4 gv[2][2];
+#pragma unroll
+        for (int bj = 0; bj < 2; ++bj)
+#pragma unroll
+            for (int n = 0; n < 2; ++n) gv[bj][n] = 1.f + *(const f32x4*)(mrow + gate_off + lc + (bj * 128 + n * 16));
+        float sv[8], ssv[8];
+        unsigned lod[2] = {lo, lo};
+#pragma unroll
+        for (int k = 0; k < 8; ++k) {
+            const int ai = k >> 2, m = k & 3;
+            const unsigned lk = lod[k & 1];
+            float s = 0.f, ss = 0.f;
+#pragma unroll
+            for (int bj = 0; bj < 2; ++bj)
+#pragma unroll
+                for (int n = 0; n < 2; ++n) {
+                    f32x4 xv;
+                    if constexpr (BASE_BF16) { const u32x2 xb = *(const u32x2*)(tbh + lk + ((ai * 128 + m * 16) * DM + bj * 128 + n * 16)); xv = (f32x4){bflo(xb[0]), bfhi(xb[0]), bflo(xb[1]), bfhi(xb[1])}; }
+                    else xv = *(const f32x4*)(tbf + lk + ((ai * 128 + m * 16) * DM + bj * 128 + n * 16));
+                    const f32x4 res = ALPHA * xv + gv[bj][n] * acc[ai][bj][m][n];
+                    acc[ai][bj][m][n] = res;
+                    s += res[0] + res[1] + res[2] + res[3];
+                    ss += res[0] * res[0] + res[1] * res[1] + res[2] * res[2] + res[3] * res[3];
+                }
+            sv[k] = s; ssv[k] = ss;
+            asm volatile("" : "+v"(lod[k & 1]) : "v"(s));
+        }
+#pragma unroll
+        for (int k = 0; k < 8; ++k) {
+            float s = sv[k], ss = ssv[k];
+            s += __shfl_xor(s, 16); ss += __shfl_xor(ss, 16);
+            s += __shfl_xor(s, 32); ss += __shfl_xor(ss, 32);
+            if (fq == 0) { float* sp = ts + 2 * (lrw + (k >> 2) * 128 + (k & 3) * 16); __hip_atomic_fetch_add(sp, s, __ATOMIC_RELAXED, __HIP_MEMORY_SCOPE_AGENT); __hip_atomic_fetch_add(sp + 1, ss, __ATOMIC_RELAXED, __HIP_MEMORY_SCOPE_AGENT); }
+        }
+        asm volatile("s_waitcnt vmcnt(0)" ::: "memory");
+        unsigned* pc = cnt + (u.pm * 2 + wr) * 16;
+        if (fr + fq == 0) __hip_atomic_fetch_add(pc, 1u, __ATOMIC_RELAXED, __HIP_MEMORY_SCOPE_AGENT);
+        wait_ge(pc, 16u, tmo);
+        asm volatile("" ::: "memory");
+        float sa8[8], sb8[8];
+#pragma unroll
+        for (int k = 0; k < 8; ++k) { const float* sp = ts + 2 * (lrw + (k >> 2) * 128 + (k & 3) * 16);
+            sa8[k] = __hip_atomic_load(sp, __ATOMIC_RELAXED, __HIP_MEMORY_SCOPE_AGENT); sb8[k] = __hip_atomic_load(sp + 1, __ATOMIC_RELAXED, __HIP_MEMORY_SCOPE_AGENT); }
 #pragma unroll
         for (int ai = 0; ai < 2; ++ai)
 #pragma unroll
             for (int m = 0; m < 4; ++m) {
-                const int r0 = u.pm * 256 + ai * 128 + wr * 64 + m * 16;
-                if (r0 >= TV) continue;
-                const int r = r0 + fr;
-                const int mrow = r < TP ? 128 + (r >> 12) : r - TP;
-                const float* gate = mod + (size_t)mrow * 6144 + gate_off;
-                const float* base = r < TP ? baseP + (size_t)r * DM : baseS + (size_t)(r - TP) * DM;
-                float s = 0.f, ss = 0.f;
+                const float sa = sa8[ai * 4 + m], sb = sb8[ai * 4 + m];
+                const float mu = sa * (1.f / 1024.f), var = sb * (1.f / 1024.f) - mu * mu, rstd = rsqrtf(fmaxf(var, 0.f) + 1e-5f);
 #pragma unroll
                 for (int bj = 0; bj < 2; ++bj)
 #pragma unroll
                     for (int n = 0; n < 2; ++n) {
-                        const int c = u.pn * 256 + bj * 128 + wc * 32 + n * 16 + fq * 4;
-                        const f32x4 xv = *(const f32x4*)(base + c), gv = *(const f32x4*)(gate + c);
-                        const f32x4 res = ALPHA * xv + (1.f + gv) * acc[ai][bj][m][n];
-                        *(f32x4*)(R + (size_t)r * DM + c) = res;
-                        s += res[0] + res[1] + res[2] + res[3];
-                        ss += res[0] * res[0] + res[1] * res[1] + res[2] * res[2] + res[3] * res[3];
+                        const int co = bj * 128 + n * 16;
+                        const f32x4 y = (acc[ai][bj][m][n] - mu) * rstd * *(const f32x4*)(lw + u.pn * 256 + lc + co) + *(const f32x4*)(lb + u.pn * 256 + lc + co);
+                        if constexpr (OUT_BF16) { u32x2 yo; yo[0] = cvt_pk_bf16(y[0], y[1]); yo[1] = cvt_pk_bf16(y[2], y[3]); *(u32x2*)(tyh + lo + ((ai * 128 + m * 16) * DM + co)) = yo; }
+                        else *(f32x4*)(tyf + lo + ((ai * 128 + m * 16) * DM + co)) = y;
+                        if (H) { const f32x4 hv = y * (1.f + *(const f32x4*)(mrow + h_off + 1024 + lc + co)) + *(const f32x4*)(mrow + h_off + lc + co);
+                                 u32x2 o; o[0] = cvt_pk_bf16(hv[0], hv[1]); o[1] = cvt_pk_bf16(hv[2], hv[3]); *(u32x2*)(H + torg + lo + ((ai * 128 + m * 16) * DM + co)) = o; }
                     }
-                s += __shfl_xor(s, 16); ss += __shfl_xor(ss, 16);
-                s += __shfl_xor(s, 32); ss += __shfl_xor(ss, 32);
-                if (fq == 0) { atomicAdd(stat + 2 * r, s); atomicAdd(stat + 2 * r + 1, ss); }
             }
     }
 };
 
 struct EpiUp {
-    static constexpr bool PERM = true;
+    static constexpr bool PERM = true, ALIGNED = true;
     bf16_t* F;
     __device__ __forceinline__ void operator()(const f32x4 (&acc)[2][2][4][2], const Unit& u, int wr, int wc, int fr, int fq) const {
 #pragma unroll
@@ -298,10 +349,10 @@
     }
 };
 
-__device__ void phase_prep(const Params& p, unsigned char* shm) {
+__device__ __forceinline__ void prep_tiles(const Params& p, unsigned char* shm, int tt0, int tt1, int stride) {
     const int tid = threadIdx.x;
     bf16_t* tile = (bf16_t*)shm;
-    for (int tt = blockIdx.x; tt < 1152; tt += gridDim.x) {
+    for (int tt = tt0; tt < tt1; tt += stride) {
         const float* src; bf16_t* dst; int ld, K, mode, t;
         if (tt < 176) { t = tt; src = p.w_in; ld = INW; K = DM; dst = (bf16_t*)(p.ws + WS_WIN); mode = 1; }
         else if (tt < 240) { t = tt - 176; src = p.w_out; ld = DM; K = DM; dst = (bf16_t*)(p.ws + WS_WOUT); mode = 0; }
@@ -321,11 +372,15 @@
           for (int j = 0; j < 4; ++j) *(u32x4*)(dst + (size_t)(rt * 64 + pr) * K + kt * 256 + (kc + 8 * j) * 8) = *(const u32x4*)(tile + pr * 264 + (kc + 8 * j) * 8); }
         __syncthreads();
     }
+}
+__device__ __forceinline__ void prep_misc(const Params& p) {
+    const int tid = threadIdx.x;
     const int gt = blockIdx.x * 512 + tid, gs = gridDim.x * 512;
     bf16_t* sc = (bf16_t*)(p.ws + WS_SC);
     for (int i = gt; i < 256 * DM; i += gs) { const int r = i >> 10, k = i & 1023; float v = 0.f; if (r < 128) v = silu_f(p.c_sample[r * DM + k]); else if (r < 136) v = silu_f(p.c_prompt[(r - 128) * DM + k]); sc[i] = f2bf(v); }
     float* st = (float*)(p.ws + WS_STAT1);
     for (int i = gt; i < TPAD * 4; i += gs) st[i] = 0.f;
+    for (int i = gt; i < 528 * 16; i += gs) ((unsigned*)(p.ws + WS_CNT))[i] = 0u;
     float* ra = (float*)(p.ws + WS_ROPEA); float* rr = (float*)(p.ws + WS_ROPER);
     for (int i = gt; i < 4097 * 72; i += gs) {
         const int pos = i / 72, f = i % 72;
@@ -339,22 +394,27 @@
     }
 }
 
-__device__ void phase_modulate(const Params& p) {
+__device__ __forceinline__ void phase_modulate(const Params& p) {
     const float* mod = (const float*)(p.ws + WS_MOD); bf16_t* H = (bf16_t*)(p.ws + WS_H);
     const int gt = blockIdx.x * 512 + threadIdx.x, gs = gridDim.x * 512;
-    for (int i = gt; i < TV * 128; i += gs) {
-        const int r = i >> 7, c = (i & 127) * 8;
-        const float* xr = r < TP ? p.x_prompt + (size_t)r * DM : p.x_sample + (size_t)(r - TP) * DM;
-        const int mrow = r < TP ? 128 + (r >> 12) : r - TP;
-        const float* sh = mod + (size_t)mrow * 6144; const float* scl = sh + 1024;
-        const f32x4 x0 = *(const f32x4*)(xr + c), x1 = *(const f32x4*)(xr + c + 4);
-        const f32x4 h0 = x0 * (1.f + *(const f32x4*)(scl + c)) + *(const f32x4*)(sh + c), h1 = x1 * (1.f + *(const f32x4*)(scl + c + 4)) + *(const f32x4*)(sh + c + 4);
-        u32x4 pk; pk[0] = cvt_pk_bf16(h0[0], h0[1]); pk[1] = cvt_pk_bf16(h0[2], h0[3]); pk[2] = cvt_pk_bf16(h1[0], h1[1]); pk[3] = cvt_pk_bf16(h1[2], h1[3]);
-        *(u32x4*)(H + (size_t)r * DM + c) = pk;
-    }
-}
-
-__device__ void attn_item(const Params& p, unsigned char* shm, int item) {
+    constexpr int NCH = TV * 128;
+    for (int i0 = gt; i0 < NCH; i0 += 4 * gs) {
+        f32x4 x0[4], x1[4];
+#pragma unroll
+        for (int u = 0; u < 4; ++u) { const int i = i0 + u * gs; if (i < NCH) { const int r = i >> 7, c = (i & 127) * 8;
+            const float* xr = r < TP ? p.x_prompt + (size_t)r * DM : p.x_sample + (size_t)(r - TP) * DM;
+            x0[u] = __builtin_nontemporal_load((const f32x4*)(xr + c)); x1[u] = __builtin_nontemporal_load((const f32x4*)(xr + c + 4)); } }
+#pragma unroll
+        for (int u = 0; u < 4; ++u) { const int i = i0 + u * gs; if (i < NCH) { const int r = i >> 7, c = (i & 127) * 8;
+            const int mrow = r < TP ? 128 + (r >> 12) : r - TP;
+            const float* sh = mod + (size_t)mrow * 6144; const float* scl = sh + 1024;
+            const f32x4 h0 = x0[u] * (1.f + *(const f32x4*)(scl + c)) + *(const f32x4*)(sh + c), h1 = x1[u] * (1.f + *(const f32x4*)(scl + c + 4)) + *(const f32x4*)(sh + c + 4);
+            u32x4 pk; pk[0] = cvt_pk_bf16(h0[0], h0[1]); pk[1] = cvt_pk_bf16(h0[2], h0[3]); pk[2] = cvt_pk_bf16(h1[0], h1[1]); pk[3] = cvt_pk_bf16(h1[2], h1[3]);
+            *(u32x4*)(H + (size_t)r * DM + c) = pk; } }
+    }
+}
+
+__device__ __forceinline__ void attn_item(const Params& p, unsigned char* shm, int item) {
     const int tid = threadIdx.x, wid = tid >> 6, lane = tid & 63, lr = lane & 15, g = lane >> 4;
     const int b = item >> 6, kvh = (item >> 5) & 1, n = item & 31;
     const bf16_t* Z = (const bf16_t*)(p.ws + WS_Z); bf16_t* MIX = (bf16_t*)(p.ws + WS_MIX);
@@ -437,7 +497,7 @@
     __syncthreads();
 }
 
-__device__ void retu_item(const Params& p, unsigned char* shm, int item) {
+__device__ __forceinline__ void retu_item(const Params& p, unsigned char* shm, int item) {
     const int tid = threadIdx.x, wid = tid >> 6, lane = tid & 63, lr = lane & 15, g = lane >> 4;
     const int b = item >> 7, h = (item >> 5) & 3, c = item & 31;
     const bf16_t* Z = (const bf16_t*)(p.ws + WS_Z); float* UT = (float*)(p.ws + WS_H);
@@ -479,21 +539,28 @@
     __syncthreads();
 }
 
-__device__ void phase_scan(const Params& p) {
+__device__ __forceinline__ void phase_scan(const Params& p) {
     const float* UT = (const float*)(p.ws + WS_H); bf16_t* SST = (bf16_t*)(p.ws + WS_SST);
     const int gt = blockIdx.x * 512 + threadIdx.x, gs = gridDim.x * 512;
-    for (int i = gt; i < 32 * 16384; i += gs) {
-        const int bh = i >> 14, ed = i & 16383, e = ed >> 7, d = ed & 127, h = bh & 3;
+    for (int i = gt; i < 32 * 4096; i += gs) {
+        const int bh = i >> 12, ed = (i & 4095) * 4, e = ed >> 7, d = ed & 127, h = bh & 3;
         const float gL = __expf(log_gamma(h) * 128.f);
-        float s = 0.f;
+        f32x4 s = (f32x4){0.f, 0.f, 0.f, 0.f};
         const float* up = UT + (size_t)bh * 32 * 16384 + ed; bf16_t* sp = SST + (size_t)bh * 32 * 16384 + ed;
-#pragma unroll 8
-        for (int c = 0; c < 32; ++c) { const float uv = up[(size_t)c * 16384]; sp[(size_t)c * 16384] = f2bf(s); s = gL * s + uv; }
-        p.out[O_RP + ((size_t)bh * 128 + ret_dim(d)) * 128 + e] = s;
-    }
-}
-
-__device__ void reto_item(const Params& p, unsigned char* shm, int item) {
+#pragma unroll
+        for (int c0 = 0; c0 < 32; c0 += 16) {
+            f32x4 uv[16];
+#pragma unroll
+            for (int c = 0; c < 16; ++c) uv[c] = __builtin_nontemporal_load((const f32x4*)(up + (size_t)(c0 + c) * 16384));
+#pragma unroll
+            for (int c = 0; c < 16; ++c) { u32x2 o; o[0] = cvt_pk_bf16(s[0], s[1]); o[1] = cvt_pk_bf16(s[2], s[3]); *(u32x2*)(sp + (size_t)(c0 + c) * 16384) = o; s = gL * s + uv[c]; }
+        }
+#pragma unroll
+        for (int k = 0; k < 4; ++k) p.out[O_RP + ((size_t)bh * 128 + ret_dim(d + k)) * 128 + e] = s[k];
+    }
+}
+
+__device__ __forceinline__ void reto_item(const Params& p, unsigned char* shm, int item) {
     const int tid = threadIdx.x, wid = tid >> 6, lane = tid & 63, lr = lane & 15, g = lane >> 4;
     const int b = item >> 7, h = (item >> 5) & 3, c = item & 31;
     const bf16_t* Z = (const bf16_t*)(p.ws + WS_Z); const bf16_t* SST = (const bf16_t*)(p.ws + WS_SST); bf16_t* MIX = (bf16_t*)(p.ws + WS_MIX);
@@ -590,7 +657,7 @@
     __syncthreads();
 }
 
-__device__ void sample_att(const Params& p, unsigned char* shm, int b) {
+__device__ __forceinline__ void sample_att(const Params& p, unsigned char* shm, int b) {
     const int tid = threadIdx.x, wid = tid >> 6, lane = tid & 63;
     const bf16_t* zrow = (const bf16_t*)(p.ws + WS_Z) + (size_t)(TP + b) * INW; bf16_t* mixrow = (bf16_t*)(p.ws + WS_MIX) + (size_t)(TP + b) * DM;
     float* sm = (float*)shm;
@@ -640,7 +707,7 @@
     }
     __syncthreads();
 }
-__device__ void sample_ret(const Params& p, unsigned char* shm, int item) {
+__device__ __forceinline__ void sample_ret(const Params& p, unsigned char* shm, int item) {
     const int tid = threadIdx.x, b = item >> 2, h = item & 3;
     const bf16_t* zrow = (const bf16_t*)(p.ws + WS_Z) + (size_t)(TP + b) * INW; bf16_t* mixrow = (bf16_t*)(p.ws + WS_MIX) + (size_t)(TP + b) * DM;
     float* sm = (float*)shm;
@@ -693,21 +760,32 @@
         if (NB == 2) { const bf16x8 w1 = *(const bf16x8*)(b1 + k); acc1 = __builtin_amdgcn_mfma_f32_16x16x32_bf16(w1, a, acc1, 0, 0, 0); }
     }
 }
-__device__ void sg_res(const Params& p, int item, const bf16_t* A, const bf16_t* Bt, int K, const float* base, int gate_off, float* stat) {
+__device__ __forceinline__ void sg_ln(const Params& p, int item, const bf16_t* A, const bf16_t* Bt, int K, const float* base, int gate_off, float* stat, unsigned* cnt,
+                                      const float* lw, const float* lb, bf16_t* H, int h_off) {
     const int tid = threadIdx.x, wid = tid >> 6, lane = tid & 63, lr = lane & 15, g = lane >> 4;
     const int n0 = item * 16, m = 16 * wid + lr;
     f32x4 acc = (f32x4){0.f, 0.f, 0.f, 0.f}, dummy = acc;
     sg_mma<1>(A + (size_t)(TP + m) * K + 8 * g, Bt + (size_t)(n0 + lr) * K + 8 * g, nullptr, K, acc, dummy);
     const int c = n0 + 4 * g;
-    const float* gate = (const float*)(p.ws + WS_MOD) + (size_t)m * 6144 + gate_off;
-    const f32x4 xv = *(const f32x4*)(base + (size_t)m * DM + c), gv = *(const f32x4*)(gate + c);
+    const float* mrow = (const float*)(p.ws + WS_MOD) + (size_t)m * 6144;
+    const f32x4 xv = *(const f32x4*)(base + (size_t)m * DM + c), gv = *(const f32x4*)(mrow + gate_off + c);
     const f32x4 res = ALPHA * xv + (1.f + gv) * acc;
-    *(f32x4*)(p.out + O_YS + (size_t)m * DM + c) = res;
     float s = res[0] + res[1] + res[2] + res[3], ss = res[0] * res[0] + res[1] * res[1] + res[2] * res[2] + res[3] * res[3];
     s += __shfl_xor(s, 16); ss += __shfl_xor(ss, 16); s += __shfl_xor(s, 32); ss += __shfl_xor(ss, 32);
-    if (g == 0) { atomicAdd(stat + 2 * (TP + m), s); atomicAdd(stat + 2 * (TP + m) + 1, ss); }
-}
-__device__ void sg_up(const Params& p, int item) {
+    if (g == 0) { __hip_atomic_fetch_add(stat + 2 * (TP + m), s, __ATOMIC_RELAXED, __HIP_MEMORY_SCOPE_AGENT); __hip_atomic_fetch_add(stat + 2 * (TP + m) + 1, ss, __ATOMIC_RELAXED, __HIP_MEMORY_SCOPE_AGENT); }
+    asm volatile("s_waitcnt vmcnt(0)" ::: "memory");
+    unsigned* pc = cnt + wid * 16;
+    if (lane == 0) __hip_atomic_fetch_add(pc, 1u, __ATOMIC_RELAXED, __HIP_MEMORY_SCOPE_AGENT);
+    wait_ge(pc, 64u, (unsigned*)(p.ws + WS_CNT) + 527 * 16 + 8);
+    asm volatile("" ::: "memory");
+    const float sa = __hip_atomic_load(stat + 2 * (TP + m), __ATOMIC_RELAXED, __HIP_MEMORY_SCOPE_AGENT), sb = __hip_atomic_load(stat + 2 * (TP + m) + 1, __ATOMIC_RELAXED, __HIP_MEMORY_SCOPE_AGENT);
+    const float mu = sa * (1.f / 1024.f), var = sb * (1.f / 1024.f) - mu * mu, rstd = rsqrtf(fmaxf(var, 0.f) + 1e-5f);
+    const f32x4 y = (res - mu) * rstd * *(const f32x4*)(lw + c) + *(const f32x4*)(lb + c);
+    *(f32x4*)(p.out + O_YS + (size_t)m * DM + c) = y;
+    if (H) { const f32x4 hv = y * (1.f + *(const f32x4*)(mrow + h_off + 1024 + c)) + *(const f32x4*)(mrow + h_off + c);
+             u32x2 o; o[0] = cvt_pk_bf16(hv[0], hv[1]); o[1] = cvt_pk_bf16(hv[2], hv[3]); *(u32x2*)(H + (size_t)(TP + m) * DM + c) = o; }
+}
+__device__ __forceinline__ void sg_up(const Params& p, int item) {
     const int tid = threadIdx.x, wid = tid >> 6, lane = tid & 63, lr = lane & 15, g = lane >> 4;
     const int n0 = item * 16, m = 16 * wid + lr, pn = n0 >> 7, off = n0 & 127;
     const bf16_t* A = (const bf16_t*)(p.ws + WS_H); const bf16_t* Bt = (const bf16_t*)(p.ws + WS_WUP);
@@ -715,38 +793,6 @@
     sg_mma<2>(A + (size_t)(TP + m) * DM + 8 * g, Bt + (size_t)(256 * pn + off + lr) * DM + 8 * g, Bt + (size_t)(256 * pn + 128 + off + lr) * DM + 8 * g, DM, ag, au);
     u32x2 o; o[0] = cvt_pk_bf16(silu_f(ag[0]) * au[0], silu_f(ag[1]) * au[1]); o[1] = cvt_pk_bf16(silu_f(ag[2]) * au[2], silu_f(ag[3]) * au[3]);
     *(u32x2*)((bf16_t*)(p.ws + WS_Z) + (size_t)(TP + m) * DFF + n0 + 4 * g) = o;
-}
-
-__device__ void phase_ln1(const Params& p) {
-    const float* mod = (const float*)(p.ws + WS_MOD); const float* stat = (const float*)(p.ws + WS_STAT1); bf16_t* H = (bf16_t*)(p.ws + WS_H);
-    const int gt = blockIdx.x * 512 + threadIdx.x, gs = gridDim.x * 512;
-    for (int i = gt; i < TV * 128; i += gs) {
-        const int r = i >> 7, c = (i & 127) * 8;
-        float* yr = p.out + (size_t)r * DM + c;
-        const float mu = stat[2 * r] * (1.f / 1024.f), var = stat[2 * r + 1] * (1.f / 1024.f) - mu * mu, rstd = rsqrtf(fmaxf(var, 0.f) + 1e-5f);
-        const int mrow = r < TP ? 128 + (r >> 12) : r - TP;
-        const float* sh = mod + (size_t)mrow * 6144 + 3072 + c; const float* scl = sh + 1024;
-        f32x4 y0 = *(const f32x4*)yr, y1 = *(const f32x4*)(yr + 4);
-        y0 = (y0 - mu) * rstd * *(const f32x4*)(p.ln1_w + c) + *(const f32x4*)(p.ln1_b + c);
-        y1 = (y1 - mu) * rstd * *(const f32x4*)(p.ln1_w + c + 4) + *(const f32x4*)(p.ln1_b + c + 4);
-        *(f32x4*)yr = y0; *(f32x4*)(yr + 4) = y1;
-        const f32x4 h0 = y0 * (1.f + *(const f32x4*)scl) + *(const f32x4*)sh, h1 = y1 * (1.f + *(const f32x4*)(scl + 4)) + *(const f32x4*)(sh + 4);
-        u32x4 pk; pk[0] = cvt_pk_bf16(h0[0], h0[1]); pk[1] = cvt_pk_bf16(h0[2], h0[3]); pk[2] = cvt_pk_bf16(h1[0], h1[1]); pk[3] = cvt_pk_bf16(h1[2], h1[3]);
-        *(u32x4*)(H + (size_t)r * DM + c) = pk;
-    }
-}
-__device__ void phase_ln2(const Params& p) {
-    const float* stat = (const float*)(p.ws + WS_STAT2);
-    const int gt = blockIdx.x * 512 + threadIdx.x, gs = gridDim.x * 512;
-    for (int i = gt; i < TV * 128; i += gs) {
-        const int r = i >> 7, c = (i & 127) * 8;
-        float* yr = p.out + (size_t)r * DM + c;
-        const float mu = stat[2 * r] * (1.f / 1024.f), var = stat[2 * r + 1] * (1.f / 1024.f) - mu * mu, rstd = rsqrtf(fmaxf(var, 0.f) + 1e-5f);
-        f32x4 y0 = *(const f32x4*)yr, y1 = *(const f32x4*)(yr + 4);
-        y0 = (y0 - mu) * rstd * *(const f32x4*)(p.ln2_w + c) + *(const f32x4*)(p.ln2_b + c);
-        y1 = (y1 - mu) * rstd * *(const f32x4*)(p.ln2_w + c + 4) + *(const f32x4*)(p.ln2_b + c + 4);
-        *(f32x4*)yr = y0; *(f32x4*)(yr + 4) = y1;
-    }
 }
 
 #define XB_TMO      128
@@ -845,8 +891,9 @@
 #define PH_BEGIN(n) if ((ONLY < 0 || ONLY == n) && ph_lo <= n && n < ph_hi) { if (n > ph_lo && coop) GSYNC(); for (int rep_ = 0; rep_ < (REP_PH == n ? 2 : 1); ++rep_) { if (rep_) GSYNC(); const Params p = load_params();
 #define PH_END } }
     for (int i_ = 0; i_ < REP_SYNC; ++i_) GSYNC();
-    PH_BEGIN(0) phase_prep(p, shm); PH_END
-    PH_BEGIN(1) { pg8::Gemm g{(const bf16_t*)(p.ws + WS_SC), (const bf16_t*)(p.ws + WS_WADA), 256, 6144, DM}; pg8::StaticOrder S; S.init(g.M, g.N, G, bid);
+    PH_BEGIN(0) { prep_tiles(p, shm, 768 + bid, 1152, G); prep_misc(p); } PH_END
+    PH_BEGIN(1) { if (bid >= 24) prep_tiles(p, shm, bid - 24, 768, G - 24);
+                  pg8::Gemm g{(const bf16_t*)(p.ws + WS_SC), (const bf16_t*)(p.ws + WS_WADA), 256, 6144, DM}; pg8::StaticOrder S; S.init(g.M, g.N, G, bid);
                   EpiAda E{(float*)(p.ws + WS_MOD), p.b_ada_mix, p.b_ada_ffn}; pg8::gemm_phase(lds, g, S, E); } PH_END
     PH_BEGIN(2) phase_modulate(p); PH_END
     PH_BEGIN(3) { pg8::Gemm g{(const bf16_t*)(p.ws + WS_H), (const bf16_t*)(p.ws + WS_WIN), TPAD, INW, DM}; pg8::StaticOrder S; S.init(g.M, g.N, G, bid);
@@ -854,17 +901,19 @@
     PH_BEGIN(4) { for (int it = bid; it < 1024; it += G) retu_item(p, shm, it); for (int it = bid; it < 512; it += G) attn_item(p, shm, it); for (int it = G - 1 - bid; it < 512; it += G) sample_ret(p, shm, it); for (int it = bid; it < 128; it += G) sample_att(p, shm, it); } PH_END
     PH_BEGIN(5) phase_scan(p); PH_END
     PH_BEGIN(6) for (int it = bid; it < 1024; it += G) reto_item(p, shm, it); PH_END
-    PH_BEGIN(7) { for (int it = G - 1 - bid; it < 64; it += G) sg_res(p, it, (const bf16_t*)(p.ws + WS_MIX), (const bf16_t*)(p.ws + WS_WOUT), DM, p.x_sample, 2048, (float*)(p.ws + WS_STAT1));
+    PH_BEGIN(7) { for (int it = G - 1 - bid; it < 64; it += G) sg_ln(p, it, (const bf16_t*)(p.ws + WS_MIX), (const bf16_t*)(p.ws + WS_WOUT), DM, p.x_sample, 2048, (float*)(p.ws + WS_STAT1),
+                                                                       (unsigned*)(p.ws + WS_CNT) + 512 * 16, p.ln1_w, p.ln1_b, (bf16_t*)(p.ws + WS_H), 3072);
                   pg8::Gemm g{(const bf16_t*)(p.ws + WS_MIX), (const bf16_t*)(p.ws + WS_WOUT), TP, DM, DM}; pg8::StaticOrder S; S.init(g.M, g.N, G, bid);
-                  EpiRes E{p.x_prompt, p.x_sample, p.out, (const float*)(p.ws + WS_MOD), 2048, (float*)(p.ws + WS_STAT1)}; pg8::gemm_phase(lds, g, S, E); } PH_END
-    PH_BEGIN(8) phase_ln1(p); PH_END
+                  EpiLn<false, true> E{p.x_prompt, p.ws + WS_MIX, (const float*)(p.ws + WS_MOD), 2048, (float*)(p.ws + WS_STAT1), (unsigned*)(p.ws + WS_CNT), p.ln1_w, p.ln1_b, (bf16_t*)(p.ws + WS_H), 3072, (unsigned*)(p.ws + WS_CNT) + 527 * 16 + 8};
+                  pg8::gemm_phase(lds, g, S, E); } PH_END
     PH_BEGIN(9) { for (int it = G - 1 - bid; it < 176; it += G) sg_up(p, it);
                   pg8::Gemm g{(const bf16_t*)(p.ws + WS_H), (const bf16_t*)(p.ws + WS_WUP), TP, 2 * DFF, DM}; pg8::StaticOrder S; S.init(g.M, g.N, G, bid);
                   EpiUp E{(bf16_t*)(p.ws + WS_Z)}; pg8::gemm_phase(lds, g, S, E); } PH_END
-    PH_BEGIN(10) { for (int it = G - 1 - bid; it < 64; it += G) sg_res(p, it, (const bf16_t*)(p.ws + WS_Z), (const bf16_t*)(p.ws + WS_WDOWN), DFF, p.out + O_YS, 3072 + 2048, (float*)(p.ws + WS_STAT2));
+    PH_BEGIN(10) { for (int it = G - 1 - bid; it < 64; it += G) sg_ln(p, it, (const bf16_t*)(p.ws + WS_Z), (const bf16_t*)(p.ws + WS_WDOWN), DFF, p.out + O_YS, 3072 + 2048, (float*)(p.ws + WS_STAT2),
+                                                                        (unsigned*)(p.ws + WS_CNT) + 520 * 16, p.ln2_w, p.ln2_b, nullptr, 0);
                    pg8::Gemm g{(const bf16_t*)(p.ws + WS_Z), (const bf16_t*)(p.ws + WS_WDOWN), TP, DM, DFF}; pg8::StaticOrder S; S.init(g.M, g.N, G, bid);
-                   EpiRes E{p.out + O_YP, p.out + O_YS, p.out, (const float*)(p.ws + WS_MOD), 3072 + 2048, (float*)(p.ws + WS_STAT2)}; pg8::gemm_phase(lds, g, S, E); } PH_END
-    PH_BEGIN(11) phase_ln2(p); PH_END
+                   EpiLn<true, false> E{p.ws + WS_MIX, p.out, (const float*)(p.ws + WS_MOD), 3072 + 2048, (float*)(p.ws + WS_STAT2), (unsigned*)(p.ws + WS_CNT) + 256 * 16, p.ln2_w, p.ln2_b, nullptr, 0, (unsigned*)(p.ws + WS_CNT) + 527 * 16 + 8};
+                   pg8::gemm_phase(lds, g, S, E); } PH_END
 }
 
 extern "C" void kernel_launch(void* const* d_in, const int* in_sizes, int n_in, void* d_out, int out_size, void* d_ws, size_t ws_size, hipStream_t stream) {
```
